# Optimization experiments

Hardware: AMD Instinct MI355X
Metric: run time of the kernel (lower is better)

The kernel has to match this reference:

```python
"""One inference step (prompt + sample groups) of a 2-layer hybrid autoregressive decoder.

Trunk: layer i uses token mixer (i mod 2): 0 -> gated DeltaNet (chunked gated delta rule with a
short causal conv on q/k/v and per-head decay), 1 -> causal multi-scale pooling mixer
(windows 2/4/8/16 on four channel groups). Every layer is followed by a dense SwiGLU FFN.
Each sub-layer: u = x*(1+scale)+shift (adaLN from conditioning c), x <- LayerNorm(alpha*x + gate*f(u)),
alpha = (2*DEPTH)^(1/4) (DeepNorm post-norm).

Inputs:
  x_prompt (BATCH, SEQ, D_MODEL), x_sample (DEC_BATCH, DEC_SEQ, D_MODEL)
  c_prompt (BATCH, D_MODEL), c_sample (DEC_BATCH, D_MODEL)
  state_gdn_S    (N_GDN_LAYERS, DEC_BATCH, GDN_NV, GDN_DK, GDN_DV)  recurrent delta-rule state
  state_gdn_conv (N_GDN_LAYERS, DEC_BATCH, CONV_W-1, CONV_DIM)       last q/k/v pre-conv rows
  state_pool     (N_POOL_LAYERS, DEC_BATCH, POOL_BUF, D_MODEL)       last 15 pooling-input rows
  weights (see setup_inputs)
Returns tuple:
  (y_prompt (BATCH, SEQ, D_MODEL),
   y_sample (DEC_BATCH, DEC_SEQ, D_MODEL),
   prompt_gdn_S    (N_GDN_LAYERS, BATCH, GDN_NV, GDN_DK, GDN_DV),
   prompt_gdn_conv (N_GDN_LAYERS, BATCH, CONV_W-1, CONV_DIM),
   prompt_pool     (N_POOL_LAYERS, BATCH, POOL_BUF, D_MODEL),
   sample_gdn_S    (N_GDN_LAYERS, DEC_BATCH, GDN_NV, GDN_DK, GDN_DV),
   sample_gdn_conv (N_GDN_LAYERS, DEC_BATCH, CONV_W-1, CONV_DIM),
   sample_pool     (N_POOL_LAYERS, DEC_BATCH, POOL_BUF, D_MODEL))
"""
import jax, jax.numpy as jnp
from jax import lax

D_MODEL = 1024
BATCH = 8
SEQ = 2048
DEPTH = 2
DEC_BATCH = 128
DEC_SEQ = 1
PAST_LEN = 16384

N_MIXERS = 2
N_GDN_LAYERS = (DEPTH + 1) // 2
N_POOL_LAYERS = DEPTH // 2
GDN_NK = 8
GDN_NV = 16
GDN_DK = 128
GDN_DV = 128
KEY_DIM = GDN_NK * GDN_DK
VALUE_DIM = GDN_NV * GDN_DV
CONV_W = 4
CONV_DIM = 2 * KEY_DIM + VALUE_DIM
IN_DIM = CONV_DIM + VALUE_DIM + 2 * GDN_NV
CHUNK = 64
POOL_WINDOWS = (2, 4, 8, 16)
POOL_GROUPS = len(POOL_WINDOWS)
POOL_G = D_MODEL // POOL_GROUPS
POOL_BUF = max(POOL_WINDOWS) - 1
D_FF = ((8 * D_MODEL + 3 * 256 - 1) // (3 * 256)) * 256
DN_ALPHA = (2 * DEPTH) ** 0.25
DN_BETA = (8 * DEPTH) ** -0.25
LN_EPS = 1e-5
NORM_EPS = 1e-6


F32 = jnp.float32


def layer_norm(x, g, b):
    xf = x.astype(F32)
    mu = jnp.mean(xf, -1, keepdims=True)
    var = jnp.mean(jnp.square(xf - mu), -1, keepdims=True)
    return ((xf - mu) * lax.rsqrt(var + LN_EPS) * g.astype(F32) + b.astype(F32)).astype(x.dtype)


def l2norm(x):
    return x * lax.rsqrt(jnp.sum(jnp.square(x), -1, keepdims=True) + NORM_EPS)


def causal_conv(qkv, prev, w):
    L = qkv.shape[1]
    ext = jnp.concatenate([prev.astype(qkv.dtype), qkv], axis=1)
    y = sum(ext[:, j:j + L] * w[j] for j in range(CONV_W))
    return jax.nn.silu(y), ext[:, L:]


def gated_delta_rule(q, k, v, g, beta, S0):
    """Chunked (WY) form of S_t = a_t S_{t-1} + beta_t k_t (v_t - a_t S_{t-1}^T k_t)^T, o_t = S_t^T q_t.
    Exactly per-token causal. q,k (B,H,L,DK), v (B,H,L,DV), g/beta (B,H,L), S0 (B,H,DK,DV)."""
    B, H, L, DK = q.shape
    DV = v.shape[-1]
    C = min(CHUNK, L)
    pad = (-L) % C
    if pad:
        pw = lambda t: jnp.pad(t, [(0, 0), (0, 0), (0, pad)] + [(0, 0)] * (t.ndim - 3))
        q, k, v, g, beta = pw(q), pw(k), pw(v), pw(g), pw(beta)
    N = (L + pad) // C
    q = q.reshape(B, H, N, C, DK)
    k = k.reshape(B, H, N, C, DK)
    v = v.reshape(B, H, N, C, DV)
    beta = beta.reshape(B, H, N, C)
    g = jnp.cumsum(g.reshape(B, H, N, C), axis=-1)
    tri = jnp.tril(jnp.ones((C, C), bool))
    strict = jnp.tril(jnp.ones((C, C), bool), -1)
    decay = jnp.exp(jnp.where(tri, g[..., :, None] - g[..., None, :], -jnp.inf))
    kb = k * beta[..., None]
    A = jnp.where(strict, jnp.einsum('bhncd,bhnsd->bhncs', kb, k) * decay, 0.0)
    lhs = A + jnp.eye(C, dtype=F32)
    rhs = jnp.concatenate([v * beta[..., None], kb * jnp.exp(g)[..., None]], axis=-1)
    sol = lax.linalg.triangular_solve(lhs, rhs, left_side=True, lower=True)
    value, k_cum = sol[..., :DV], sol[..., DV:]
    attn_local = jnp.where(tri, jnp.einsum('bhncd,bhnsd->bhncs', q, k) * decay, 0.0)
    q_dec = q * jnp.exp(g)[..., None]
    k_dec = k * jnp.exp(g[..., -1:] - g)[..., None]
    g_last = jnp.exp(g[..., -1])

    def step(S, inp):
        qd, kc, val, al, kd, gl = inp
        v_new = val - jnp.einsum('bhcd,bhde->bhce', kc, S)
        o = jnp.einsum('bhcd,bhde->bhce', qd, S) + jnp.einsum('bhcs,bhse->bhce', al, v_new)
        S = S * gl[..., None, None] + jnp.einsum('bhcd,bhce->bhde', kd, v_new)
        return S, o

    mv = lambda t: jnp.moveaxis(t, 2, 0)
    S, o = lax.scan(step, S0, (mv(q_dec), mv(k_cum), mv(value), mv(attn_local), mv(k_dec), mv(g_last)))
    o = jnp.moveaxis(o, 0, 2).reshape(B, H, N * C, DV)[:, :, :L]
    return o, S


def gdn_mixer(u, S0, conv0, w_in, conv_w, A_log, dt_bias, norm_w, w_out):
    B, L, _ = u.shape
    proj = jnp.einsum('bld,de->ble', u, w_in)
    qkv = proj[..., :CONV_DIM]
    z = proj[..., CONV_DIM:CONV_DIM + VALUE_DIM]
    b = proj[..., CONV_DIM + VALUE_DIM:CONV_DIM + VALUE_DIM + GDN_NV]
    a = proj[..., CONV_DIM + VALUE_DIM + GDN_NV:]
    y, conv_new = causal_conv(qkv, conv0, conv_w)
    y = y.astype(F32)
    rep = GDN_NV // GDN_NK
    q = l2norm(y[..., :KEY_DIM].reshape(B, L, GDN_NK, GDN_DK))
    k = l2norm(y[..., KEY_DIM:2 * KEY_DIM].reshape(B, L, GDN_NK, GDN_DK))
    q = jnp.repeat(q, rep, axis=2) * (GDN_DK ** -0.5)
    k = jnp.repeat(k, rep, axis=2)
    v = y[..., 2 * KEY_DIM:].reshape(B, L, GDN_NV, GDN_DV)
    beta = jax.nn.sigmoid(b.astype(F32))
    g = -jnp.exp(A_log.astype(F32)) * jax.nn.softplus(a.astype(F32) + dt_bias.astype(F32))
    th = lambda t: jnp.swapaxes(t, 1, 2)
    o, S = gated_delta_rule(th(q), th(k), th(v), th(g), th(beta), S0.astype(F32))
    o = jnp.swapaxes(o, 1, 2)
    o = o * lax.rsqrt(jnp.mean(jnp.square(o), -1, keepdims=True) + NORM_EPS) * norm_w.astype(F32)
    o = o * jax.nn.silu(z.reshape(B, L, GDN_NV, GDN_DV).astype(F32))
    out = jnp.einsum('blv,vd->bld', o.reshape(B, L, VALUE_DIM).astype(u.dtype), w_out)
    return out, S.astype(S0.dtype), conv_new.astype(conv0.dtype)


def pool_mixer(u, prev, pos0, w_pool, pool_scale):
    B, L, D = u.shape
    uf = u.astype(F32)
    ext = jnp.concatenate([prev.astype(F32), uf], axis=1)
    cs = jnp.concatenate([jnp.zeros((B, 1, D), F32), jnp.cumsum(ext, axis=1)], axis=1)
    end = cs[:, POOL_BUF + 1:]
    pos = pos0 + jnp.arange(L)
    means = []
    for gi, w in enumerate(POOL_WINDOWS):
        sl = slice(gi * POOL_G, (gi + 1) * POOL_G)
        start = cs[:, POOL_BUF + 1 - w:POOL_BUF + 1 - w + L, sl]
        cnt = jnp.minimum(pos + 1, w).astype(F32)[None, :, None]
        means.append((end[..., sl] - start) / cnt)
    pooled = jnp.concatenate(means, axis=-1) - uf
    h = jnp.einsum('blgc,gce->blge', pooled.reshape(B, L, POOL_GROUPS, POOL_G), w_pool.astype(F32))
    h = h.reshape(B, L, D) * pool_scale.astype(F32)
    return h.astype(u.dtype), ext[:, L:].astype(prev.dtype)


def swiglu(u, w_up, w_down):
    h = jnp.einsum('bld,df->blf', u, w_up)
    gt, up = h[..., :D_FF], h[..., D_FF:]
    return jnp.einsum('blf,fd->bld', jax.nn.silu(gt) * up, w_down)


def run_group(x, c, gdn_S, gdn_conv, pool_buf, pos0, ada_w, ada_b, ln_g, ln_b,
              gdn_w_in, gdn_conv_w, gdn_A_log, gdn_dt_bias, gdn_norm_w, gdn_w_out,
              pool_w, pool_scale, ffn_w_up, ffn_w_down):
    mod = jnp.einsum('bd,lde->lbe', jax.nn.silu(c), ada_w) + ada_b[:, None, :]
    y = x
    new_S, new_conv, new_pool = [], [], []
    for i in range(DEPTH):
        sh_m, sc_m, ga_m, sh_f, sc_f, ga_f = jnp.split(mod[i][:, None, :], 6, axis=-1)
        u = y * (1 + sc_m) + sh_m
        j = i // N_MIXERS
        if i % N_MIXERS == 0:
            h, S, cv = gdn_mixer(u, gdn_S[j], gdn_conv[j], gdn_w_in[j], gdn_conv_w[j], gdn_A_log[j],
                                 gdn_dt_bias[j], gdn_norm_w[j], gdn_w_out[j])
            new_S.append(S)
            new_conv.append(cv)
        else:
            h, pb = pool_mixer(u, pool_buf[j], pos0, pool_w[j], pool_scale[j])
            new_pool.append(pb)
        y = layer_norm(DN_ALPHA * y + ga_m * h, ln_g[i, 0], ln_b[i, 0])
        u = y * (1 + sc_f) + sh_f
        y = layer_norm(DN_ALPHA * y + ga_f * swiglu(u, ffn_w_up[i], ffn_w_down[i]), ln_g[i, 1], ln_b[i, 1])
    return y, jnp.stack(new_S), jnp.stack(new_conv), jnp.stack(new_pool)


def setup_inputs(seed: int = 0) -> dict:
    key = jax.random.key(seed)
    ks = jax.random.split(key, 24)
    nrm = lambda k, s, sc: jax.random.normal(k, s, F32) * sc
    D = D_MODEL
    ada_b = jnp.concatenate([
        nrm(ks[5], (DEPTH, 2 * D), 0.02),
        1.0 + nrm(ks[6], (DEPTH, D), 0.02),
        nrm(ks[7], (DEPTH, 2 * D), 0.02),
        1.0 + nrm(ks[8], (DEPTH, D), 0.02)], axis=-1)
    w_in = nrm(ks[9], (N_GDN_LAYERS, D, IN_DIM), D ** -0.5)
    v_cols = (jnp.arange(IN_DIM) >= 2 * KEY_DIM) & (jnp.arange(IN_DIM) < CONV_DIM)
    w_in = w_in * jnp.where(v_cols, DN_BETA, 1.0)
    return {
        "x_prompt": nrm(ks[0], (BATCH, SEQ, D), 1.0),
        "x_sample": nrm(ks[1], (DEC_BATCH, DEC_SEQ, D), 1.0),
        "c_prompt": nrm(ks[2], (BATCH, D), 1.0),
        "c_sample": nrm(ks[3], (DEC_BATCH, D), 1.0),
        "state_gdn_S": nrm(ks[4], (N_GDN_LAYERS, DEC_BATCH, GDN_NV, GDN_DK, GDN_DV), 0.1),
        "state_gdn_conv": nrm(ks[10], (N_GDN_LAYERS, DEC_BATCH, CONV_W - 1, CONV_DIM), 1.0),
        "state_pool": nrm(ks[11], (N_POOL_LAYERS, DEC_BATCH, POOL_BUF, D), 1.0),
        "ada_w": nrm(ks[12], (DEPTH, D, 6 * D), 0.1 * D ** -0.5),
        "ada_b": ada_b,
        "ln_g": 1.0 + nrm(ks[13], (DEPTH, 2, D), 0.02),
        "ln_b": nrm(ks[14], (DEPTH, 2, D), 0.02),
        "gdn_w_in": w_in,
        "gdn_conv_w": nrm(ks[15], (N_GDN_LAYERS, CONV_W, CONV_DIM), CONV_W ** -0.5),
        "gdn_A_log": jnp.log(jax.random.uniform(ks[16], (N_GDN_LAYERS, GDN_NV), F32, 1.0, 16.0)),
        "gdn_dt_bias": nrm(ks[17], (N_GDN_LAYERS, GDN_NV), 0.1),
        "gdn_norm_w": 1.0 + nrm(ks[18], (N_GDN_LAYERS, GDN_DV), 0.02),
        "gdn_w_out": nrm(ks[19], (N_GDN_LAYERS, VALUE_DIM, D), DN_BETA * VALUE_DIM ** -0.5),
        "pool_w": nrm(ks[20], (N_POOL_LAYERS, POOL_GROUPS, POOL_G, POOL_G), DN_BETA * POOL_G ** -0.5),
        "pool_scale": 1.0 + nrm(ks[21], (N_POOL_LAYERS, D), 0.02),
        "ffn_w_up": nrm(ks[22], (DEPTH, D, 2 * D_FF), D ** -0.5),
        "ffn_w_down": nrm(ks[23], (DEPTH, D_FF, D), DN_BETA * D_FF ** -0.5),
    }


def reference(x_prompt, x_sample, c_prompt, c_sample, state_gdn_S, state_gdn_conv, state_pool,
              ada_w, ada_b, ln_g, ln_b, gdn_w_in, gdn_conv_w, gdn_A_log, gdn_dt_bias, gdn_norm_w,
              gdn_w_out, pool_w, pool_scale, ffn_w_up, ffn_w_down):
    B = x_prompt.shape[0]
    dt = x_prompt.dtype
    zS = jnp.zeros((N_GDN_LAYERS, B, GDN_NV, GDN_DK, GDN_DV), dt)
    zC = jnp.zeros((N_GDN_LAYERS, B, CONV_W - 1, CONV_DIM), dt)
    zP = jnp.zeros((N_POOL_LAYERS, B, POOL_BUF, D_MODEL), dt)
    y_prompt, p_S, p_conv, p_pool = run_group(
        x_prompt, c_prompt, zS, zC, zP, 0, ada_w, ada_b, ln_g, ln_b, gdn_w_in, gdn_conv_w,
        gdn_A_log, gdn_dt_bias, gdn_norm_w, gdn_w_out, pool_w, pool_scale, ffn_w_up, ffn_w_down)
    y_sample, s_S, s_conv, s_pool = run_group(
        x_sample, c_sample, state_gdn_S, state_gdn_conv, state_pool, PAST_LEN, ada_w, ada_b, ln_g, ln_b,
        gdn_w_in, gdn_conv_w, gdn_A_log, gdn_dt_bias, gdn_norm_w, gdn_w_out, pool_w, pool_scale,
        ffn_w_up, ffn_w_down)
    return (y_prompt, y_sample, p_S, p_conv, p_pool, s_S, s_conv, s_pool)
```

## Files before the change

### kernel.hip

```cpp
#include <hip/hip_runtime.h>
#include <hip/hip_cooperative_groups.h>
#include <cstdio>
namespace cg = cooperative_groups;

#define LAS __attribute__((address_space(3)))
#define DI __device__ __forceinline__
typedef unsigned short bf16_t;
typedef short bf16x8 __attribute__((ext_vector_type(8)));
typedef float f32x4 __attribute__((ext_vector_type(4)));
typedef float f32x2 __attribute__((ext_vector_type(2)));
typedef unsigned u32x4 __attribute__((ext_vector_type(4)));
typedef unsigned u32x2 __attribute__((ext_vector_type(2)));
typedef __bf16 bf2_t __attribute__((ext_vector_type(2)));

constexpr int D = 1024, TP = 16384, TS = 128, TT = TP + TS, MP = 16640, NBC = 136, SEQ = 2048;
constexpr int NPROJ = 6144, INPAD = 6400, INDIM = 6176, DFF = 2816, CONVD = 4096;
constexpr float DN_ALPHA = 1.4142135623730951f;
constexpr int NTHR = 512;
constexpr int LDS_BYTES = 147456;

constexpr size_t WS_WT_IN = 0;
constexpr size_t WS_WT_OUT = WS_WT_IN + (size_t)INPAD * 1024 * 2;
constexpr size_t WS_WT_UP = WS_WT_OUT + (size_t)1024 * 2048 * 2;
constexpr size_t WS_WT_DOWN = WS_WT_UP + (size_t)2 * 5632 * 1024 * 2;
constexpr size_t WS_WT_POOL = WS_WT_DOWN + (size_t)2 * 1024 * DFF * 2;
constexpr size_t WS_MOD = WS_WT_POOL + (size_t)4 * 256 * 256 * 2;
constexpr size_t WS_BA = WS_MOD + (size_t)2 * NBC * 6144 * 4;
constexpr size_t WS_GC = WS_BA + (size_t)MP * 32 * 4;
constexpr size_t WS_SSQ = WS_GC + (size_t)TP * 16 * 4;
constexpr size_t WS_U = WS_SSQ + (size_t)TP * 16 * 4 * 4;
constexpr size_t WS_PROJ = WS_U + (size_t)MP * 1024 * 2;
constexpr size_t WS_Q = WS_PROJ + (size_t)MP * NPROJ * 2;
constexpr size_t WS_KT = WS_Q + (size_t)TP * 1024 * 2;
constexpr size_t WS_KCUM = WS_KT + (size_t)TP * 1024 * 2;
constexpr size_t WS_VALT = WS_KCUM + (size_t)TP * 2048 * 2;
constexpr size_t WS_END = WS_VALT + (size_t)TP * 2048 * 2;
constexpr size_t WS_R = WS_Q;
static_assert(WS_END <= (size_t)536870912, "workspace");
static_assert((size_t)MP * 1024 * 4 <= WS_END - WS_Q, "R alias");

constexpr size_t O_Y = 0;
constexpr size_t O_PS = (size_t)TT * 1024;
constexpr size_t O_PCONV = O_PS + (size_t)8 * 16 * 16384;
constexpr size_t O_PPOOL = O_PCONV + (size_t)8 * 3 * CONVD;
constexpr size_t O_SS = O_PPOOL + (size_t)8 * 15 * 1024;
constexpr size_t O_SCONV = O_SS + (size_t)128 * 16 * 16384;
constexpr size_t O_SPOOL = O_SCONV + (size_t)128 * 3 * CONVD;

struct Params {
    const float *x_prompt, *x_sample, *c_prompt, *c_sample, *st_S, *st_conv, *st_pool, *ada_w, *ada_b, *ln_g, *ln_b;
    const float *w_in, *conv_w, *A_log, *dt_bias, *norm_w, *w_out, *pool_w, *pool_scale, *w_up, *w_down;
    float* out; unsigned char* ws; int ph_lo, ph_hi;
};

DI unsigned pk2(float a, float b) { f32x2 v = {a, b}; bf2_t r = __builtin_convertvector(v, bf2_t); return __builtin_bit_cast(unsigned, r); }
DI float bflo(unsigned u) { return __uint_as_float(u << 16); }
DI float bfhi(unsigned u) { return __uint_as_float(u & 0xffff0000u); }
DI float silu_f(float x) { return x / (1.f + __expf(-x)); }
DI float sigmoid_f(float x) { return 1.f / (1.f + __expf(-x)); }
DI float softplus_f(float x) { return fmaxf(x, 0.f) + log1pf(__expf(-fabsf(x))); }
DI u32x4 pack8(const float* f) { u32x4 w; w.x = pk2(f[0], f[1]); w.y = pk2(f[2], f[3]); w.z = pk2(f[4], f[5]); w.w = pk2(f[6], f[7]); return w; }
DI void unpack8(u32x4 w, float* f) { f[0] = bflo(w.x); f[1] = bfhi(w.x); f[2] = bflo(w.y); f[3] = bfhi(w.y); f[4] = bflo(w.z); f[5] = bfhi(w.z); f[6] = bflo(w.w); f[7] = bfhi(w.w); }
DI int batch_of(int row) { return row < TP ? (row >> 11) : (8 + row - TP); }
#define MFMA16(a, b, c) __builtin_amdgcn_mfma_f32_16x16x32_bf16((a), (b), (c), 0, 0, 0)

namespace pg8 {
constexpr int BM = 256, BK = 64, HALF = 128, HTB = HALF * BK * 2, STAGE_BYTES = 8 * HTB, NXCD = 8, WGM = 8;
DI int lds_byte(int r, int c) { const int st = (r >> 4) * 2 + (c >> 5), rr = r & 15, cc = c & 31, ob = rr * 64 + cc * 2; return st * 1024 + (ob ^ (((ob >> 9) & 1) << 5)); }
DI void stage_rc(int b, int& R, int& C) { const int st = b / 1024, sb = b % 1024, swz = sb ^ (((sb >> 9) & 1) << 5); R = (st >> 1) * 16 + swz / 64; C = (st & 1) * 32 + (swz % 64) / 2; }
DI int perm32(int rho) { const int n = rho >> 4, i = rho & 15; return 8 * (i >> 2) + 4 * n + (i & 3); }
struct Unit { int pm, pn; };
struct Gemm { const bf16_t* A; const bf16_t* Bt; int lda, ldb, K; int a_pn_off; };
struct StaticOrder {
    int nM, nN, nwg, G, c;
    DI void init(int M, int N, int G_, int c_) { nM = M / BM; nN = N / BM; nwg = nM * nN; G = G_; c = c_; }
    DI bool next(int i, Unit& u) const {
        const long L = (long)i * G + c; if (L >= nwg) return false;
        int wgid = (int)L; { const int q = nwg / NXCD, r = nwg % NXCD, xcd = wgid % NXCD, off = wgid / NXCD; wgid = (xcd < r ? xcd * (q + 1) : r * (q + 1) + (xcd - r) * q) + off; }
        const int nig = WGM * nN, gid = wgid / nig, fm = gid * WGM, gsz = (nM - fm) < WGM ? (nM - fm) : WGM;
        u.pm = fm + ((wgid % nig) % gsz); u.pn = (wgid % nig) / gsz; return true;
    }
};
template <class Epi>
DI void gemm_phase(LAS unsigned char* lds, const Gemm g, const StaticOrder& S, const Epi& E) {
    const int tid = threadIdx.x, wid = __builtin_amdgcn_readfirstlane(tid >> 6), lane = tid & 63, wr = wid >> 2, wc = wid & 3, fr = lane & 15, fq = lane >> 4;
    const int K = g.K, nt = K / BK;
    unsigned voffA[2], voffB[2];
#pragma unroll
    for (int i = 0; i < 2; ++i) { int R, C; stage_rc(tid * 16 + i * 8192, R, C); const int Rb = Epi::PERM ? ((R & ~31) + perm32(R & 31)) : R;
        voffA[i] = (unsigned)(R * g.lda + C) * 2u; voffB[i] = (unsigned)(Rb * g.ldb + C) * 2u; }
    const size_t kstep = (size_t)(BK * 2);
    const size_t hA = (size_t)HALF * g.lda * 2, hB = (size_t)HALF * g.ldb * 2;
    const unsigned ldsw = (unsigned)wid * 1024u;
    const int aoff = lds_byte(wr * 64 + fr, fq * 8), boff = lds_byte(wc * 32 + fr, fq * 8);
#define PG8_SA(b, h) (((b) * 2 + (h)) * HTB)
#define PG8_SB(b, h) ((4 + (b) * 2 + (h)) * HTB)
#define PG8_STAGE(bufoff, gbase, voff) do { _Pragma("unroll") for (int _i = 0; _i < 2; ++_i) \
        __builtin_amdgcn_global_load_lds((const unsigned*)((const char*)(gbase) + (voff)[_i]), (LAS unsigned*)(lds + (bufoff) + ldsw + _i * 8192), 16, 0, 0); } while (0)
#define PG8_LDA(dst, b, h) do { _Pragma("unroll") for (int m = 0; m < 4; ++m) _Pragma("unroll") for (int k = 0; k < 2; ++k) dst[m][k] = *(const LAS bf16x8*)(lds + PG8_SA(b, h) + aoff + m * 2048 + k * 1024); } while (0)
#define PG8_LDB(dst, b, h) do { _Pragma("unroll") for (int n = 0; n < 2; ++n) _Pragma("unroll") for (int k = 0; k < 2; ++k) dst[n][k] = *(const LAS bf16x8*)(lds + PG8_SB(b, h) + boff + n * 2048 + k * 1024); } while (0)
#define PG8_MMA(ai, bj, At, Bt) do { __builtin_amdgcn_s_setprio(1); _Pragma("unroll") for (int m = 0; m < 4; ++m) _Pragma("unroll") for (int n = 0; n < 2; ++n) _Pragma("unroll") for (int k = 0; k < 2; ++k) \
        acc[ai][bj][m][n] = __builtin_amdgcn_mfma_f32_16x16x32_bf16(Bt[n][k], At[m][k], acc[ai][bj][m][n], 0, 0, 0); __builtin_amdgcn_s_setprio(0); } while (0)
#define PG8_WAIT_V(n) asm volatile("s_waitcnt vmcnt(" #n ")" ::: "memory")
#define PG8_WAIT_L(n) asm volatile("s_waitcnt lgkmcnt(" #n ")" ::: "memory")
#define PG8_BAR __builtin_amdgcn_s_barrier()
#define PG8_SCHED __builtin_amdgcn_sched_barrier(0)
    Unit cur, nxt; int ui = 0;
    if (!S.next(0, cur)) return;
    f32x4 acc[2][2][4][2];
#pragma unroll
    for (int a = 0; a < 2; ++a)
#pragma unroll
        for (int b = 0; b < 2; ++b)
#pragma unroll
            for (int m = 0; m < 4; ++m)
#pragma unroll
                for (int n = 0; n < 2; ++n) acc[a][b][m][n] = (f32x4){0.f, 0.f, 0.f, 0.f};
    bf16x8 At[4][2], B0[2][2], B1[2][2];
    const char* cA = (const char*)g.A + (size_t)cur.pm * 2 * hA + (size_t)cur.pn * g.a_pn_off; const char* cB = (const char*)g.Bt + (size_t)cur.pn * 2 * hB;
    PG8_STAGE(PG8_SB(0, 0), cB, voffB); PG8_STAGE(PG8_SB(0, 1), cB + hB, voffB); PG8_STAGE(PG8_SA(0, 0), cA, voffA); PG8_STAGE(PG8_SA(0, 1), cA + hA, voffA);
    if (wr == 1) PG8_BAR;
    PG8_WAIT_V(2); PG8_BAR;
    PG8_STAGE(PG8_SB(1, 0), cB + kstep, voffB); PG8_STAGE(PG8_SA(1, 0), cA + kstep, voffA); PG8_STAGE(PG8_SB(1, 1), cB + hB + kstep, voffB);
    PG8_WAIT_V(6); PG8_BAR;
    for (;;) {
        const bool has_next = S.next(ui + 1, nxt);
        const char* nA = has_next ? (const char*)g.A + (size_t)nxt.pm * 2 * hA + (size_t)nxt.pn * g.a_pn_off : cA; const char* nB = has_next ? (const char*)g.Bt + (size_t)nxt.pn * 2 * hB : cB;
        for (int t = 0; t < nt; t += 2) {
            const bool last = (t == nt - 2);
            const char* a1 = cA + (size_t)(t + 1) * kstep;
            const char* a2 = last ? nA : cA + (size_t)(t + 2) * kstep; const char* b2 = last ? nB : cB + (size_t)(t + 2) * kstep;
            const char* a3 = a2 + kstep; const char* b3 = b2 + kstep;
            PG8_LDB(B0, 0, 0); PG8_LDB(B1, 0, 1); PG8_SCHED; PG8_LDA(At, 0, 0); PG8_STAGE(PG8_SA(1, 1), a1 + hA, voffA);
            PG8_WAIT_V(8); PG8_WAIT_L(0); PG8_BAR; PG8_MMA(0, 0, At, B0); PG8_MMA(0, 1, At, B1); PG8_BAR; PG8_SCHED;
            PG8_LDA(At, 0, 1); PG8_STAGE(PG8_SB(0, 0), b2, voffB); PG8_STAGE(PG8_SB(0, 1), b2 + hB, voffB); PG8_STAGE(PG8_SA(0, 0), a2, voffA);
            PG8_WAIT_V(8); PG8_WAIT_L(0); PG8_BAR; PG8_MMA(1, 0, At, B0); PG8_MMA(1, 1, At, B1); PG8_BAR; PG8_SCHED;
            PG8_LDB(B0, 1, 0); PG8_LDB(B1, 1, 1); PG8_SCHED; PG8_LDA(At, 1, 0); PG8_STAGE(PG8_SA(0, 1), a2 + hA, voffA);
            PG8_WAIT_V(8); PG8_WAIT_L(0); PG8_BAR; PG8_MMA(0, 0, At, B0); PG8_MMA(0, 1, At, B1); PG8_BAR; PG8_SCHED;
            PG8_LDA(At, 1, 1); PG8_STAGE(PG8_SB(1, 0), b3, voffB); PG8_STAGE(PG8_SB(1, 1), b3 + hB, voffB); PG8_STAGE(PG8_SA(1, 0), a3, voffA);
            PG8_WAIT_V(8); PG8_WAIT_L(0); PG8_BAR; PG8_MMA(1, 0, At, B0); PG8_MMA(1, 1, At, B1); PG8_BAR; PG8_SCHED;
        }
        if (wr == 0) PG8_BAR;
        E(acc, cur, wr, wc, fr, fq);
        if (!has_next) break;
#pragma unroll
        for (int a = 0; a < 2; ++a)
#pragma unroll
            for (int b = 0; b < 2; ++b)
#pragma unroll
                for (int m = 0; m < 4; ++m)
#pragma unroll
                    for (int n = 0; n < 2; ++n) acc[a][b][m][n] = (f32x4){0.f, 0.f, 0.f, 0.f};
        cur = nxt; cA = nA; cB = nB; ++ui;
        if (wr == 1) PG8_BAR;
    }
    PG8_WAIT_V(0);
    PG8_BAR;
#undef PG8_SA
#undef PG8_SB
#undef PG8_STAGE
#undef PG8_LDA
#undef PG8_LDB
#undef PG8_MMA
#undef PG8_WAIT_V
#undef PG8_WAIT_L
#undef PG8_BAR
#undef PG8_SCHED
}

struct EpiInProj {
    static constexpr bool PERM = true;
    bf16_t* proj; float* ba;
    DI void operator()(const f32x4 (&acc)[2][2][4][2], const Unit& u, int wr, int wc, int fr, int fq) const {
        const int row0 = u.pm * BM + wr * 64 + fr;
        if (u.pn < 24) {
            const int col0 = u.pn * BM + wc * 32 + 8 * fq;
#pragma unroll
            for (int ai = 0; ai < 2; ++ai)
#pragma unroll
                for (int m = 0; m < 4; ++m) { bf16_t* rowp = proj + (size_t)(row0 + ai * HALF + m * 16) * NPROJ + col0;
#pragma unroll
                    for (int bj = 0; bj < 2; ++bj) { const f32x4 v0 = acc[ai][bj][m][0], v1 = acc[ai][bj][m][1];
                        u32x4 w; w.x = pk2(v0[0], v0[1]); w.y = pk2(v0[2], v0[3]); w.z = pk2(v1[0], v1[1]); w.w = pk2(v1[2], v1[3]);
                        *(u32x4*)(rowp + bj * HALF) = w; } }
        } else if (wc == 0) {
#pragma unroll
            for (int ai = 0; ai < 2; ++ai)
#pragma unroll
                for (int m = 0; m < 4; ++m) { float* rowp = ba + (size_t)(row0 + ai * HALF + m * 16) * 32 + 8 * fq;
                    *(f32x4*)(rowp) = acc[ai][0][m][0]; *(f32x4*)(rowp + 4) = acc[ai][0][m][1]; }
        }
    }
};
struct EpiRes {
    static constexpr bool PERM = false;
    const float* res_p; const float* res_s;
    const float* gate;
    const float* cscale; float* R;
    DI void operator()(const f32x4 (&acc)[2][2][4][2], const Unit& u, int wr, int wc, int fr, int fq) const {
        const int row0 = u.pm * BM + wr * 64 + fr, col0 = u.pn * BM + wc * 32 + 4 * fq;
        f32x4 cs[2][2];
#pragma unroll
        for (int bj = 0; bj < 2; ++bj)
#pragma unroll
            for (int n = 0; n < 2; ++n) cs[bj][n] = cscale ? *(const f32x4*)(cscale + col0 + bj * HALF + n * 16) : (f32x4){1.f, 1.f, 1.f, 1.f};
#pragma unroll
        for (int ai = 0; ai < 2; ++ai)
#pragma unroll
            for (int m = 0; m < 4; ++m) { const int row = row0 + ai * HALF + m * 16;
                if (row < TT) {
                    const float* rp = (row < TP ? res_p + (size_t)row * D : res_s + (size_t)(row - TP) * D) + col0;
                    const float* gp = gate + (size_t)batch_of(row) * 6144 + col0;
                    float* op = R + (size_t)row * D + col0;
#pragma unroll
                    for (int bj = 0; bj < 2; ++bj)
#pragma unroll
                        for (int n = 0; n < 2; ++n) { const f32x4 rv = *(const f32x4*)(rp + bj * HALF + n * 16), gv = *(const f32x4*)(gp + bj * HALF + n * 16);
                            *(f32x4*)(op + bj * HALF + n * 16) = rv * DN_ALPHA + gv * (acc[ai][bj][m][n] * cs[bj][n]); }
                } }
    }
};
struct EpiSwiGLU {
    static constexpr bool PERM = true;
    bf16_t* H;
    DI void operator()(const f32x4 (&acc)[2][2][4][2], const Unit& u, int wr, int wc, int fr, int fq) const {
        const int row0 = u.pm * BM + wr * 64 + fr, col0 = u.pn * HALF + wc * 32 + 8 * fq;
#pragma unroll
        for (int ai = 0; ai < 2; ++ai)
#pragma unroll
            for (int m = 0; m < 4; ++m) { float h[8];
#pragma unroll
                for (int n = 0; n < 2; ++n)
#pragma unroll
                    for (int j = 0; j < 4; ++j) h[n * 4 + j] = silu_f(acc[ai][0][m][n][j]) * acc[ai][1][m][n][j];
                *(u32x4*)(H + (size_t)(row0 + ai * HALF + m * 16) * DFF + col0) = pack8(h); }
    }
};
}

DI void transpose_tile(const float* __restrict__ src, int N, int k0, int n0, bf16_t* __restrict__ dst, int ldd, int drow0, LAS float* tile, int tid) {
#pragma unroll
    for (int i = 0; i < 2; ++i) { const int kr = (tid >> 4) + 32 * i, c4 = (tid & 15) * 4; f32x4 v = {0.f, 0.f, 0.f, 0.f};
        if (n0 + c4 < N) v = *(const f32x4*)(src + (size_t)(k0 + kr) * N + n0 + c4);
        LAS float* t = tile + kr * 65 + c4; t[0] = v[0]; t[1] = v[1]; t[2] = v[2]; t[3] = v[3]; }
    __syncthreads();
    const int n = tid >> 3, kc = (tid & 7) * 8; float f[8];
#pragma unroll
    for (int i = 0; i < 8; ++i) f[i] = tile[(kc + i) * 65 + n];
    *(u32x4*)(dst + (size_t)(drow0 + n) * ldd + k0 + kc) = pack8(f);
    __syncthreads();
}
DI void mod_item(const Params& p, int item, LAS unsigned char* lds, int tid) {
    const int l = item / 96, nb = item % 96, n0 = nb * 64;
    const int w = tid >> 6, lane = tid & 63, cgp = w & 1, ks = w >> 1, fr = lane & 15, fq = lane >> 4;
    const float* W = p.ada_w + (size_t)l * 1024 * 6144 + n0 + 32 * cgp + 2 * fr;
    f32x4 acc[9][2];
#pragma unroll
    for (int mb = 0; mb < 9; ++mb) { acc[mb][0] = (f32x4){0.f, 0.f, 0.f, 0.f}; acc[mb][1] = (f32x4){0.f, 0.f, 0.f, 0.f}; }
    for (int st = 0; st < 8; ++st) {
        const int k0 = ks * 256 + st * 32 + fq * 8;
        f32x2 wv[8];
#pragma unroll
        for (int i = 0; i < 8; ++i) wv[i] = *(const f32x2*)(W + (size_t)(k0 + i) * 6144);
        u32x4 t0, t1; t0.x = pk2(wv[0].x, wv[1].x); t0.y = pk2(wv[2].x, wv[3].x); t0.z = pk2(wv[4].x, wv[5].x); t0.w = pk2(wv[6].x, wv[7].x);
        t1.x = pk2(wv[0].y, wv[1].y); t1.y = pk2(wv[2].y, wv[3].y); t1.z = pk2(wv[4].y, wv[5].y); t1.w = pk2(wv[6].y, wv[7].y);
        const bf16x8 b0 = __builtin_bit_cast(bf16x8, t0), b1 = __builtin_bit_cast(bf16x8, t1);
#pragma unroll
        for (int mb = 0; mb < 9; ++mb) { const int row = 16 * mb + fr; u32x4 aw = {0u, 0u, 0u, 0u};
            if (row < NBC) { const float* cp = (row < 8 ? p.c_prompt + (size_t)row * D : p.c_sample + (size_t)(row - 8) * D) + k0;
                const f32x4 c0 = *(const f32x4*)cp, c1 = *(const f32x4*)(cp + 4);
                aw.x = pk2(silu_f(c0[0]), silu_f(c0[1])); aw.y = pk2(silu_f(c0[2]), silu_f(c0[3])); aw.z = pk2(silu_f(c1[0]), silu_f(c1[1])); aw.w = pk2(silu_f(c1[2]), silu_f(c1[3])); }
            const bf16x8 a = __builtin_bit_cast(bf16x8, aw);
            acc[mb][0] = MFMA16(a, b0, acc[mb][0]); acc[mb][1] = MFMA16(a, b1, acc[mb][1]); }
    }
    LAS f32x4* red = (LAS f32x4*)lds;
    if (ks > 0) {
#pragma unroll
        for (int mb = 0; mb < 9; ++mb)
#pragma unroll
            for (int e = 0; e < 2; ++e) red[((((ks - 1) * 2 + cgp) * 9 + mb) * 2 + e) * 64 + lane] = acc[mb][e];
    }
    __syncthreads();
    if (ks == 0) {
        float* mod = (float*)(p.ws + WS_MOD);
#pragma unroll
        for (int mb = 0; mb < 9; ++mb) {
#pragma unroll
            for (int e = 0; e < 2; ++e)
#pragma unroll
                for (int s = 0; s < 3; ++s) acc[mb][e] += red[(((s * 2 + cgp) * 9 + mb) * 2 + e) * 64 + lane];
            const int col = n0 + 32 * cgp + 2 * fr; const f32x2 bb = *(const f32x2*)(p.ada_b + (size_t)l * 6144 + col);
#pragma unroll
            for (int r = 0; r < 4; ++r) { const int row = 16 * mb + 4 * fq + r;
                if (row < NBC) { f32x2 o = {acc[mb][0][r] + bb.x, acc[mb][1][r] + bb.y}; *(f32x2*)(mod + ((size_t)(l * NBC + row)) * 6144 + col) = o; } }
        }
    }
    __syncthreads();
}
DI void phase0(const Params& p, LAS unsigned char* lds) {
    const int tid = threadIdx.x, G = gridDim.x, bx = blockIdx.x;
    for (int it = bx; it < 192; it += G) mod_item(p, it, lds, tid);
    LAS float* tile = (LAS float*)lds;
    for (int t = bx; t < 6352; t += G) {
        const float* src; int N, k0, n0, ldd, drow0; bf16_t* dst;
        if (t < 1552) { const int kt = t % 16, nt = t / 16; src = p.w_in; N = INDIM; k0 = 64 * kt; n0 = 64 * nt; dst = (bf16_t*)(p.ws + WS_WT_IN); ldd = 1024; drow0 = n0; }
        else if (t < 2064) { const int q = t - 1552, kt = q % 32, nt = q / 32; src = p.w_out; N = 1024; k0 = 64 * kt; n0 = 64 * nt; dst = (bf16_t*)(p.ws + WS_WT_OUT); ldd = 2048; drow0 = n0; }
        else if (t < 4880) { const int q = t - 2064, l = q / 1408, r = q % 1408, kt = r % 16, nt = r / 16; src = p.w_up + (size_t)l * 1024 * 5632; N = 5632; k0 = 64 * kt; n0 = 64 * nt;
            dst = (bf16_t*)(p.ws + WS_WT_UP) + (size_t)l * 5632 * 1024; ldd = 1024;
            drow0 = n0 < DFF ? 256 * (n0 / 128) + (n0 % 128) : 256 * ((n0 - DFF) / 128) + 128 + ((n0 - DFF) % 128); }
        else if (t < 6288) { const int q = t - 4880, l = q / 704, r = q % 704, kt = r % 44, nt = r / 44; src = p.w_down + (size_t)l * DFF * 1024; N = 1024; k0 = 64 * kt; n0 = 64 * nt;
            dst = (bf16_t*)(p.ws + WS_WT_DOWN) + (size_t)l * 1024 * DFF; ldd = DFF; drow0 = n0; }
        else { const int q = t - 6288, g = q / 16, r = q % 16, kt = r % 4, nt = r / 4; src = p.pool_w + (size_t)g * 65536; N = 256; k0 = 64 * kt; n0 = 64 * nt;
            dst = (bf16_t*)(p.ws + WS_WT_POOL) + (size_t)g * 65536; ldd = 256; drow0 = n0; }
        transpose_tile(src, N, k0, n0, dst, ldd, drow0, tile, tid);
    }
    { u32x4* z = (u32x4*)((bf16_t*)(p.ws + WS_WT_IN) + (size_t)6208 * 1024); const u32x4 zz = {0u, 0u, 0u, 0u};
      for (int i = bx * NTHR + tid; i < 192 * 1024 / 8; i += G * NTHR) z[i] = zz; }
}

DI void phase_u0(const Params& p) {
    const float* mod = (const float*)(p.ws + WS_MOD); bf16_t* U = (bf16_t*)(p.ws + WS_U);
    for (int i = blockIdx.x * NTHR + threadIdx.x; i < MP * 128; i += gridDim.x * NTHR) {
        const int row = i >> 7, c = (i & 127) * 8; float o[8];
        if (row < TT) { const float* xp = (row < TP ? p.x_prompt + (size_t)row * D : p.x_sample + (size_t)(row - TP) * D) + c; const float* mp = mod + (size_t)batch_of(row) * 6144 + c;
            const f32x4 x0 = *(const f32x4*)xp, x1 = *(const f32x4*)(xp + 4), h0 = *(const f32x4*)mp, h1 = *(const f32x4*)(mp + 4), s0 = *(const f32x4*)(mp + 1024), s1 = *(const f32x4*)(mp + 1028);
#pragma unroll
            for (int j = 0; j < 4; ++j) { o[j] = x0[j] * (1.f + s0[j]) + h0[j]; o[4 + j] = x1[j] * (1.f + s1[j]) + h1[j]; }
        } else {
#pragma unroll
            for (int j = 0; j < 8; ++j) o[j] = 0.f; }
        *(u32x4*)(U + (size_t)row * D + c) = pack8(o);
    }
}

template <int MODE>
DI void phase_ln(const Params& p, const float* g, const float* bb, const float* modsh  ) {
    const float* R = (const float*)(p.ws + WS_R); float* Y = p.out + O_Y; bf16_t* U = (bf16_t*)(p.ws + WS_U);
    const int lane = threadIdx.x & 63, w = threadIdx.x >> 6;
    for (int row = blockIdx.x * 8 + w; row < TT; row += gridDim.x * 8) {
        f32x4 x[4]; float s = 0.f;
#pragma unroll
        for (int i = 0; i < 4; ++i) { x[i] = *(const f32x4*)(R + (size_t)row * D + i * 256 + lane * 4); s += (x[i][0] + x[i][1]) + (x[i][2] + x[i][3]); }
#pragma unroll
        for (int o = 32; o >= 1; o >>= 1) s += __shfl_xor(s, o);
        const float mu = s * (1.f / 1024.f); float q = 0.f;
#pragma unroll
        for (int i = 0; i < 4; ++i) { x[i] = x[i] - mu; q += (x[i][0] * x[i][0] + x[i][1] * x[i][1]) + (x[i][2] * x[i][2] + x[i][3] * x[i][3]); }
#pragma unroll
        for (int o = 32; o >= 1; o >>= 1) q += __shfl_xor(q, o);
        const float rstd = rsqrtf(q * (1.f / 1024.f) + 1e-5f);
        const float* mp = MODE ? modsh + (size_t)batch_of(row) * 6144 : nullptr;
#pragma unroll
        for (int i = 0; i < 4; ++i) { const int c = i * 256 + lane * 4; const f32x4 gv = *(const f32x4*)(g + c), bv = *(const f32x4*)(bb + c);
            const f32x4 y = x[i] * rstd * gv + bv; *(f32x4*)(Y + (size_t)row * D + c) = y;
            if (MODE) { const f32x4 sh = *(const f32x4*)(mp + c), sc = *(const f32x4*)(mp + 1024 + c); const f32x4 u = y * (sc + 1.f) + sh;
                u32x2 wv; wv.x = pk2(u[0], u[1]); wv.y = pk2(u[2], u[3]); *(u32x2*)(U + (size_t)row * D + c) = wv; } }
    }
}

DI void phase_pool(const Params& p) {
    const float* Y = p.out + O_Y; const float* mod = (const float*)(p.ws + WS_MOD) + (size_t)NBC * 6144;
    bf16_t* U = (bf16_t*)(p.ws + WS_U);
    const int tid = threadIdx.x, c = tid * 2, gi = c >> 8, w = 2 << gi;
    for (int it = blockIdx.x; it < 256; it += gridDim.x) {
        const int b = it >> 5, t0 = (it & 31) * 64, rb = b * SEQ;
        const f32x2 sh = *(const f32x2*)(mod + (size_t)b * 6144 + c), sc = *(const f32x2*)(mod + (size_t)b * 6144 + 1024 + c);
        f32x2 sum = {0.f, 0.f};
        for (int j = 1; j < w; ++j) { const int t = t0 - j; if (t >= 0) { const f32x2 y = *(const f32x2*)(Y + (size_t)(rb + t) * D + c); sum += y * (sc + 1.f) + sh; } }
        for (int t = t0; t < t0 + 64; ++t) {
            const f32x2 y = *(const f32x2*)(Y + (size_t)(rb + t) * D + c); const f32x2 u = y * (sc + 1.f) + sh; sum += u;
            const float cnt = (float)(t + 1 < w ? t + 1 : w); const f32x2 pl = sum / cnt - u;
            *(unsigned*)(U + (size_t)(rb + t) * D + c) = pk2(pl.x, pl.y);
            if (t >= SEQ - 15) *(f32x2*)(p.out + O_PPOOL + ((size_t)b * 15 + (t - (SEQ - 15))) * D + c) = u;
            const int tl = t - w + 1; if (tl >= 0) { const f32x2 yl = *(const f32x2*)(Y + (size_t)(rb + tl) * D + c); sum -= yl * (sc + 1.f) + sh; }
        }
    }
    for (int sb = blockIdx.x; sb < TS; sb += gridDim.x) {
        const int b = 8 + sb, row = TP + sb;
        const f32x2 sh = *(const f32x2*)(mod + (size_t)b * 6144 + c), sc = *(const f32x2*)(mod + (size_t)b * 6144 + 1024 + c);
        const f32x2 y = *(const f32x2*)(Y + (size_t)row * D + c); const f32x2 u = y * (sc + 1.f) + sh; f32x2 sum = u;
        const float* pv = p.st_pool + (size_t)sb * 15 * D + c;
        for (int j = 1; j < w; ++j) sum += *(const f32x2*)(pv + (size_t)(15 - j) * D);
        const f32x2 pl = sum / (float)w - u; *(unsigned*)(U + (size_t)row * D + c) = pk2(pl.x, pl.y);
        float* so = p.out + O_SPOOL + (size_t)sb * 15 * D + c;
        for (int j = 0; j < 14; ++j) *(f32x2*)(so + (size_t)j * D) = *(const f32x2*)(pv + (size_t)(j + 1) * D);
        *(f32x2*)(so + (size_t)14 * D) = u;
    }
}

DI void prep_item(const Params& p, int item, LAS unsigned char* lds) {
    const int tid = threadIdx.x, lane = tid & 63, w = tid >> 6;
    const int b = item >> 8, hk = (item >> 5) & 7, n = item & 31, t0 = n * 64, R0 = b * SEQ + t0;
    const bf16_t* proj = (const bf16_t*)(p.ws + WS_PROJ); const float* ba = (const float*)(p.ws + WS_BA);
    LAS bf16_t* QL = (LAS bf16_t*)lds; LAS bf16_t* KL = (LAS bf16_t*)(lds + 17408); LAS bf16_t* KTL = (LAS bf16_t*)(lds + 34816); LAS bf16_t* VTL = (LAS bf16_t*)(lds + 53248);
    LAS float* NL = (LAS float*)(lds + 90112); LAS float* GCL = (LAS float*)(lds + 122880); LAS float* BL = (LAS float*)(lds + 123392); LAS float* SCL = (LAS float*)(lds + 123904);
    {
        const int tg = w, cgi = lane;
        const int cls = cgi < 16 ? 0 : (cgi < 32 ? 1 : 2);
        const int col = cls == 0 ? hk * 128 + cgi * 8 : (cls == 1 ? 1024 + hk * 128 + (cgi - 16) * 8 : 2048 + hk * 256 + (cgi - 32) * 8);
        float y[8][8];
#pragma unroll
        for (int tt = 0; tt < 8; ++tt)
#pragma unroll
            for (int cc = 0; cc < 8; ++cc) y[tt][cc] = 0.f;
        float wj[4][8];
#pragma unroll
        for (int j = 0; j < 4; ++j) { const f32x4 a = *(const f32x4*)(p.conv_w + (size_t)j * CONVD + col), c2 = *(const f32x4*)(p.conv_w + (size_t)j * CONVD + col + 4);
#pragma unroll
            for (int cc = 0; cc < 4; ++cc) { wj[j][cc] = a[cc]; wj[j][4 + cc] = c2[cc]; } }
#pragma unroll
        for (int i = 0; i < 11; ++i) {
            const int t = t0 + 8 * tg - 3 + i; float x[8];
            if (t >= 0) { const u32x4 v = *(const u32x4*)(proj + (size_t)(b * SEQ + t) * NPROJ + col); unpack8(v, x); }
            else {
#pragma unroll
                for (int cc = 0; cc < 8; ++cc) x[cc] = 0.f; }
#pragma unroll
            for (int j = 0; j < 4; ++j) { const int tt = i - j; if (tt >= 0 && tt < 8) {
#pragma unroll
                    for (int cc = 0; cc < 8; ++cc) y[tt][cc] += wj[j][cc] * x[cc]; } }
        }
#pragma unroll
        for (int tt = 0; tt < 8; ++tt) { float ss = 0.f;
#pragma unroll
            for (int cc = 0; cc < 8; ++cc) { y[tt][cc] = silu_f(y[tt][cc]); ss += y[tt][cc] * y[tt][cc]; }
            ss += __shfl_xor(ss, 1); ss += __shfl_xor(ss, 2); ss += __shfl_xor(ss, 4); ss += __shfl_xor(ss, 8);
            if (cls < 2) { const float sc = rsqrtf(ss + 1e-6f) * (cls == 0 ? 0.08838834764831845f : 1.f);
#pragma unroll
                for (int cc = 0; cc < 8; ++cc) y[tt][cc] *= sc; } }
        if (cls == 0) { bf16_t* Qg = (bf16_t*)(p.ws + WS_Q) + ((size_t)(b * 8 + hk) * SEQ + t0 + 8 * tg) * 128 + cgi * 8;
#pragma unroll
            for (int tt = 0; tt < 8; ++tt) { const u32x4 v = pack8(y[tt]); *(LAS u32x4*)(QL + (8 * tg + tt) * 136 + cgi * 8) = v; *(u32x4*)(Qg + (size_t)tt * 128) = v; } }
        else {
            if (cls == 1) {
#pragma unroll
                for (int tt = 0; tt < 8; ++tt) *(LAS u32x4*)(KL + (8 * tg + tt) * 136 + (cgi - 16) * 8) = pack8(y[tt]); }
            LAS bf16_t* TL = cls == 1 ? KTL + (cgi - 16) * 8 * 72 : VTL + (cgi - 32) * 8 * 72;
            bf16_t* KTg = (bf16_t*)(p.ws + WS_KT) + ((size_t)((b * 8 + hk) * 32 + n) * 128 + (cgi - 16) * 8) * 64 + 8 * tg;
#pragma unroll
            for (int cc = 0; cc < 8; ++cc) { float tcol[8];
#pragma unroll
                for (int tt = 0; tt < 8; ++tt) tcol[tt] = y[tt][cc];
                const u32x4 v = pack8(tcol); *(LAS u32x4*)(TL + cc * 72 + 8 * tg) = v;
                if (cls == 1) *(u32x4*)(KTg + (size_t)cc * 64) = v; }
        }
        if (w < 2) { const int e = w, h = 2 * hk + e, row = R0 + lane;
            const float bv = ba[(size_t)row * 32 + h], av = ba[(size_t)row * 32 + 16 + h];
            const float beta = sigmoid_f(bv); float g = -__expf(p.A_log[h]) * softplus_f(av + p.dt_bias[h]);
#pragma unroll
            for (int o = 1; o < 64; o <<= 1) { const float t = __shfl_up(g, o); if (lane >= o) g += t; }
            GCL[e * 64 + lane] = g; BL[e * 64 + lane] = beta; SCL[(e * 2 + 0) * 64 + lane] = beta; SCL[(e * 2 + 1) * 64 + lane] = beta * __expf(g);
            ((float*)(p.ws + WS_GC))[(size_t)(b * 16 + h) * SEQ + t0 + lane] = g; }
    }
    __syncthreads();
    {
        const int fr = lane & 15, fq = lane >> 4;
        for (int q = w; q < 32; q += 8) {
            const int type = q >> 4, jt = (q >> 2) & 3, it = q & 3;
            f32x4 c = {0.f, 0.f, 0.f, 0.f};
            if (it >= jt) { const LAS bf16_t* XL = type ? QL : KL;
#pragma unroll
                for (int ks = 0; ks < 4; ++ks) { const bf16x8 a = *(const LAS bf16x8*)(KL + (16 * jt + fr) * 136 + 32 * ks + fq * 8), bb = *(const LAS bf16x8*)(XL + (16 * it + fr) * 136 + 32 * ks + fq * 8);
                    c = MFMA16(a, bb, c); } }
            const int i = 16 * it + fr, j0 = 16 * jt + 4 * fq;
#pragma unroll
            for (int e = 0; e < 2; ++e) { const float gi = GCL[e * 64 + i], bi = BL[e * 64 + i]; f32x4 o;
#pragma unroll
                for (int r = 0; r < 4; ++r) { const int j = j0 + r; const float dec = __expf(gi - GCL[e * 64 + j]);
                    o[r] = type ? (i >= j ? c[r] * dec : 0.f) : (i > j ? bi * c[r] * dec : 0.f); }
                if (type == 0) *(LAS f32x4*)(NL + (e * 64 + i) * 64 + j0) = o;
                else { bf16_t* at = (bf16_t*)(p.ws + WS_U) + ((size_t)((b * 16 + 2 * hk + e) * 32 + n) * 64 + i) * 64 + j0; u32x2 wv; wv.x = pk2(o[0], o[1]); wv.y = pk2(o[2], o[3]); *(u32x2*)at = wv; } }
        }
    }
    __syncthreads();
    {
        const int e = w >> 2, part = w & 3, h = 2 * hk + e;
        const LAS bf16_t* src = part < 2 ? VTL + (e * 128 + part * 64 + lane) * 72 : KTL + ((part - 2) * 64 + lane) * 72;
        const LAS float* sc = SCL + (e * 2 + (part >> 1)) * 64; const LAS float* Ne = NL + e * 4096;
        float X[64];
#pragma unroll
        for (int k = 0; k < 8; ++k) { const u32x4 v = *(const LAS u32x4*)(src + 8 * k); float f[8]; unpack8(v, f); const f32x4 s0 = *(const LAS f32x4*)(sc + 8 * k), s1 = *(const LAS f32x4*)(sc + 8 * k + 4);
#pragma unroll
            for (int j = 0; j < 4; ++j) { X[8 * k + j] = f[j] * s0[j]; X[8 * k + 4 + j] = f[4 + j] * s1[j]; } }
#pragma unroll
        for (int i = 1; i < 64; ++i) { float a0 = 0.f, a1 = 0.f;
#pragma unroll
            for (int j4 = 0; j4 < (i + 3) / 4; ++j4) { const f32x4 nv = *(const LAS f32x4*)(Ne + i * 64 + 4 * j4);
#pragma unroll
                for (int r = 0; r < 4; ++r) if (4 * j4 + r < i) { if (r & 1) a1 += nv[r] * X[4 * j4 + r]; else a0 += nv[r] * X[4 * j4 + r]; } }
            X[i] -= a0 + a1; }
        if (part < 2) { bf16_t* vt = (bf16_t*)(p.ws + WS_VALT) + ((size_t)((b * 16 + h) * 32 + n) * 128 + part * 64 + lane) * 64;
#pragma unroll
            for (int k = 0; k < 8; ++k) *(u32x4*)(vt + 8 * k) = pack8(X + 8 * k); }
        else { bf16_t* kc = (bf16_t*)(p.ws + WS_KCUM) + ((size_t)(b * 16 + h) * SEQ + t0) * 128 + (part - 2) * 64 + lane;
#pragma unroll
            for (int i = 0; i < 64; ++i) kc[(size_t)i * 128] = (bf16_t)(pk2(X[i], 0.f) & 0xffffu); }
    }
    __syncthreads();
}
DI void phase_prep(const Params& p, LAS unsigned char* lds) {
    for (int it = blockIdx.x; it < 2048; it += gridDim.x) prep_item(p, it, lds);
    const bf16_t* proj = (const bf16_t*)(p.ws + WS_PROJ);
    for (int i = blockIdx.x * NTHR + threadIdx.x; i < 8 * 3 * 512; i += gridDim.x * NTHR) { const int c = (i & 511) * 8, bj = i >> 9, b = bj / 3, j = bj % 3;
        const u32x4 v = *(const u32x4*)(proj + (size_t)(b * SEQ + SEQ - 3 + j) * NPROJ + c); float f[8]; unpack8(v, f);
        float* o = p.out + O_PCONV + (size_t)bj * CONVD + c; *(f32x4*)o = (f32x4){f[0], f[1], f[2], f[3]}; *(f32x4*)(o + 4) = (f32x4){f[4], f[5], f[6], f[7]}; }
}

DI bf16x8 ld2x4(const bf16_t* p0) { const u32x2 a = *(const u32x2*)p0, b = *(const u32x2*)(p0 + 16); u32x4 w = {a.x, a.y, b.x, b.y}; return __builtin_bit_cast(bf16x8, w); }
DI bf16x8 packB(const f32x4& lo, const f32x4& hi) { u32x4 w = {pk2(lo[0], lo[1]), pk2(lo[2], lo[3]), pk2(hi[0], hi[1]), pk2(hi[2], hi[3])}; return __builtin_bit_cast(bf16x8, w); }
DI void scan_bh(const Params& p, int bh) {
    const int tid = threadIdx.x, lane = tid & 63, w = tid >> 6, fr = lane & 15, fq = lane >> 4;
    const int b = bh >> 4, h = bh & 15, hk = h >> 1;
    bf16_t* OG = (bf16_t*)(p.out);
    float* SSQ = (float*)(p.ws + WS_SSQ);
    if (w < 4) {
        const int dv0 = 32 * w;
        f32x4 S[8][2];
#pragma unroll
        for (int kb = 0; kb < 8; ++kb) { S[kb][0] = (f32x4){0.f, 0.f, 0.f, 0.f}; S[kb][1] = (f32x4){0.f, 0.f, 0.f, 0.f}; }
        for (int n = 0; n < 32; ++n) {
            const bf16_t* KC = (const bf16_t*)(p.ws + WS_KCUM) + ((size_t)bh * SEQ + n * 64) * 128;
            const bf16_t* QQ = (const bf16_t*)(p.ws + WS_Q) + ((size_t)(b * 8 + hk) * SEQ + n * 64) * 128;
            const bf16_t* AT = (const bf16_t*)(p.ws + WS_U) + (size_t)(bh * 32 + n) * 4096;
            const bf16_t* KTp = (const bf16_t*)(p.ws + WS_KT) + (size_t)((b * 8 + hk) * 32 + n) * 8192;
            const bf16_t* VT = (const bf16_t*)(p.ws + WS_VALT) + (size_t)(bh * 32 + n) * 8192;
            const float* gcp = (const float*)(p.ws + WS_GC) + (size_t)bh * SEQ + n * 64;
            const float gl = gcp[63], egl = __expf(gl);
            bf16x8 Sb[4][2];
#pragma unroll
            for (int ks = 0; ks < 4; ++ks) { Sb[ks][0] = packB(S[2 * ks][0], S[2 * ks + 1][0]); Sb[ks][1] = packB(S[2 * ks][1], S[2 * ks + 1][1]); }
            u32x2 vb[4][2], vs[4][2];
#pragma unroll
            for (int mt = 0; mt < 4; ++mt) {
                f32x4 pa = {0.f, 0.f, 0.f, 0.f}, pb = pa, qa = pa, qb = pa;
#pragma unroll
                for (int ks = 0; ks < 4; ++ks) { const bf16x8 ak = ld2x4(KC + (size_t)(16 * mt + fr) * 128 + 32 * ks + 4 * fq), aq = ld2x4(QQ + (size_t)(16 * mt + fr) * 128 + 32 * ks + 4 * fq);
                    pa = MFMA16(ak, Sb[ks][0], pa); pb = MFMA16(ak, Sb[ks][1], pb); qa = MFMA16(aq, Sb[ks][0], qa); qb = MFMA16(aq, Sb[ks][1], qb); }
                const u32x2 v0 = *(const u32x2*)(VT + (size_t)(dv0 + fr) * 64 + 16 * mt + 4 * fq), v1 = *(const u32x2*)(VT + (size_t)(dv0 + 16 + fr) * 64 + 16 * mt + 4 * fq);
                const f32x4 vn0 = (f32x4){bflo(v0.x), bfhi(v0.x), bflo(v0.y), bfhi(v0.y)} - pa, vn1 = (f32x4){bflo(v1.x), bfhi(v1.x), bflo(v1.y), bfhi(v1.y)} - pb;
                const f32x4 gcr = *(const f32x4*)(gcp + 16 * mt + 4 * fq);
                f32x4 eg, dd;
#pragma unroll
                for (int r = 0; r < 4; ++r) { eg[r] = __expf(gcr[r]); dd[r] = __expf(gl - gcr[r]); }
                vb[mt][0] = (u32x2){pk2(vn0[0], vn0[1]), pk2(vn0[2], vn0[3])}; vb[mt][1] = (u32x2){pk2(vn1[0], vn1[1]), pk2(vn1[2], vn1[3])};
                { const f32x4 s0 = vn0 * dd, s1 = vn1 * dd; vs[mt][0] = (u32x2){pk2(s0[0], s0[1]), pk2(s0[2], s0[3])}; vs[mt][1] = (u32x2){pk2(s1[0], s1[1]), pk2(s1[2], s1[3])}; }
                f32x4 o0 = qa * eg, o1 = qb * eg;
#pragma unroll
                for (int kk = 0; kk < 2; ++kk) if (2 * kk <= mt) { const bf16x8 aa = ld2x4(AT + (size_t)(16 * mt + fr) * 64 + 32 * kk + 4 * fq);
                    const u32x2 z2 = {0u, 0u}; const u32x2 h0 = (2 * kk + 1 <= mt) ? vb[2 * kk + 1][0] : z2, h1 = (2 * kk + 1 <= mt) ? vb[2 * kk + 1][1] : z2;
                    const u32x4 w0 = {vb[2 * kk][0].x, vb[2 * kk][0].y, h0.x, h0.y}, w1 = {vb[2 * kk][1].x, vb[2 * kk][1].y, h1.x, h1.y};
                    o0 = MFMA16(aa, __builtin_bit_cast(bf16x8, w0), o0); o1 = MFMA16(aa, __builtin_bit_cast(bf16x8, w1), o1); }
                f32x4 sq = o0 * o0 + o1 * o1;
#pragma unroll
                for (int r = 0; r < 4; ++r) { float sx = sq[r]; sx += __shfl_xor(sx, 1); sx += __shfl_xor(sx, 2); sx += __shfl_xor(sx, 4); sx += __shfl_xor(sx, 8); sq[r] = sx; }
#pragma unroll
                for (int r = 0; r < 4; ++r) { const size_t row = (size_t)b * SEQ + n * 64 + 16 * mt + 4 * fq + r; bf16_t* op = OG + row * 2048 + h * 128 + dv0 + fr;
                    op[0] = (bf16_t)(pk2(o0[r], 0.f) & 0xffffu); op[16] = (bf16_t)(pk2(o1[r], 0.f) & 0xffffu);
                    if (fr == 0) SSQ[(row * 16 + h) * 4 + w] = sq[r]; }
            }
            bf16x8 Vs[2][2];
#pragma unroll
            for (int kk = 0; kk < 2; ++kk)
#pragma unroll
                for (int ct = 0; ct < 2; ++ct) { const u32x4 wv = {vs[2 * kk][ct].x, vs[2 * kk][ct].y, vs[2 * kk + 1][ct].x, vs[2 * kk + 1][ct].y}; Vs[kk][ct] = __builtin_bit_cast(bf16x8, wv); }
#pragma unroll
            for (int kb = 0; kb < 8; ++kb) { S[kb][0] *= egl; S[kb][1] *= egl;
#pragma unroll
                for (int kk = 0; kk < 2; ++kk) { const bf16x8 aa = ld2x4(KTp + (size_t)(16 * kb + fr) * 64 + 32 * kk + 4 * fq);
                    S[kb][0] = MFMA16(aa, Vs[kk][0], S[kb][0]); S[kb][1] = MFMA16(aa, Vs[kk][1], S[kb][1]); } }
        }
        float* ps = p.out + O_PS + (size_t)bh * 16384;
#pragma unroll
        for (int kb = 0; kb < 8; ++kb)
#pragma unroll
            for (int r = 0; r < 4; ++r) { ps[(size_t)(16 * kb + 4 * fq + r) * 128 + dv0 + fr] = S[kb][0][r]; ps[(size_t)(16 * kb + 4 * fq + r) * 128 + dv0 + 16 + fr] = S[kb][1][r]; }
    }
    __threadfence();
    __syncthreads();
    const bf16_t* proj = (const bf16_t*)(p.ws + WS_PROJ);
    for (int idx = tid; idx < SEQ * 16; idx += NTHR) { const int t = idx >> 4, c8 = (idx & 15) * 8; const size_t row = (size_t)b * SEQ + t;
        bf16_t* op = OG + row * 2048 + h * 128 + c8; float o[8], z[8]; unpack8(*(const u32x4*)op, o); unpack8(*(const u32x4*)(proj + row * NPROJ + 4096 + h * 128 + c8), z);
        const f32x4 sp = *(const f32x4*)(SSQ + (row * 16 + h) * 4); const float rs = rsqrtf(((sp[0] + sp[1]) + (sp[2] + sp[3])) * (1.f / 128.f) + 1e-6f);
        const f32x4 n0 = *(const f32x4*)(p.norm_w + c8), n1 = *(const f32x4*)(p.norm_w + c8 + 4);
#pragma unroll
        for (int j = 0; j < 8; ++j) o[j] = o[j] * rs * (j < 4 ? n0[j] : n1[j - 4]) * silu_f(z[j]);
        *(u32x4*)op = pack8(o); }
}
DI void sample_item(const Params& p, int item, LAS float* sm, int gt  ) {
    const int sb = item >> 4, h = item & 15, hk = h >> 1, row = TP + sb;
    const bf16_t* proj = (const bf16_t*)(p.ws + WS_PROJ) + (size_t)row * NPROJ; const float* ba = (const float*)(p.ws + WS_BA) + (size_t)row * 32;
    const float* cs = p.st_conv + (size_t)sb * 3 * CONVD;
    LAS float* qv = sm; LAS float* kv = sm + 128; LAS float* vv = sm + 256; LAS float* red = sm + 384;
    LAS float* part = sm + 400;
    {
        const int c = gt < 128 ? hk * 128 + gt : 1024 + hk * 128 + (gt - 128);
        const float cur = bflo((unsigned)proj[c]); const float x0 = cs[c], x1 = cs[CONVD + c], x2 = cs[2 * CONVD + c];
        const float y = silu_f(p.conv_w[c] * x0 + p.conv_w[CONVD + c] * x1 + p.conv_w[2 * CONVD + c] * x2 + p.conv_w[3 * CONVD + c] * cur);
        sm[gt] = y;
        if ((h & 1) == 0) { float* so = p.out + O_SCONV + (size_t)sb * 3 * CONVD + c; so[0] = x1; so[CONVD] = x2; so[2 * CONVD] = cur; }
        if (gt < 128) { const int cv = 2048 + h * 128 + gt; const float cu = bflo((unsigned)proj[cv]); const float a0 = cs[cv], a1 = cs[CONVD + cv], a2 = cs[2 * CONVD + cv];
            vv[gt] = silu_f(p.conv_w[cv] * a0 + p.conv_w[CONVD + cv] * a1 + p.conv_w[2 * CONVD + cv] * a2 + p.conv_w[3 * CONVD + cv] * cu);
            float* so = p.out + O_SCONV + (size_t)sb * 3 * CONVD + cv; so[0] = a1; so[CONVD] = a2; so[2 * CONVD] = cu; }
    }
    __syncthreads();
    {
        const int gw = gt >> 6, l = gt & 63;
        if (gw < 3) { const float a0 = gw == 1 ? kv[l] : qv[l], a1 = gw == 1 ? kv[64 + l] : qv[64 + l], b0 = gw == 0 ? qv[l] : kv[l], b1 = gw == 0 ? qv[64 + l] : kv[64 + l];
            float s = a0 * b0 + a1 * b1;
#pragma unroll
            for (int o = 32; o >= 1; o >>= 1) s += __shfl_xor(s, o);
            if (l == 0) red[gw] = s; }
    }
    __syncthreads();
    const float qs = rsqrtf(red[0] + 1e-6f) * 0.08838834764831845f, ksc = rsqrtf(red[1] + 1e-6f), qk = red[2] * qs * ksc;
    const float beta = sigmoid_f(ba[h]), g = -__expf(p.A_log[h]) * softplus_f(ba[16 + h] + p.dt_bias[h]), eg = __expf(g);
    const int rg = gt >> 5, c4 = (gt & 31) * 4;
    const float* S0 = p.st_S + ((size_t)(sb * 16 + h) * 128 + rg * 16) * 128 + c4;
    f32x4 Sr[16]; f32x4 ks4 = {0.f, 0.f, 0.f, 0.f}, qs4 = ks4;
#pragma unroll
    for (int r = 0; r < 16; ++r) { Sr[r] = *(const f32x4*)(S0 + (size_t)r * 128); const float kr = kv[rg * 16 + r], qr = qv[rg * 16 + r]; ks4 += Sr[r] * kr; qs4 += Sr[r] * qr; }
    *(LAS f32x4*)(part + rg * 128 + c4) = ks4; *(LAS f32x4*)(part + 1024 + rg * 128 + c4) = qs4;
    __syncthreads();
    f32x4 kS = {0.f, 0.f, 0.f, 0.f}, qS = kS;
#pragma unroll
    for (int r = 0; r < 8; ++r) { kS += *(const LAS f32x4*)(part + r * 128 + c4); qS += *(const LAS f32x4*)(part + 1024 + r * 128 + c4); }
    kS *= ksc; qS *= qs;
    const f32x4 v4 = *(const LAS f32x4*)(vv + c4);
    const f32x4 vnew = (v4 - kS * eg) * beta;
    const f32x4 o4 = qS * eg + vnew * qk;
    float* S1 = p.out + O_SS + ((size_t)(sb * 16 + h) * 128 + rg * 16) * 128 + c4;
#pragma unroll
    for (int r = 0; r < 16; ++r) { const float kr = kv[rg * 16 + r] * ksc; *(f32x4*)(S1 + (size_t)r * 128) = Sr[r] * eg + vnew * kr; }
    if (rg == 0) {
        float s = (o4[0] * o4[0] + o4[1] * o4[1]) + (o4[2] * o4[2] + o4[3] * o4[3]);
#pragma unroll
        for (int o = 16; o >= 1; o >>= 1) s += __shfl_xor(s, o);
        const float rs = rsqrtf(s * (1.f / 128.f) + 1e-6f);
        const u32x2 zz = *(const u32x2*)(proj + 4096 + h * 128 + c4); const float z[4] = {bflo(zz.x), bfhi(zz.x), bflo(zz.y), bfhi(zz.y)};
        const f32x4 nw = *(const f32x4*)(p.norm_w + c4); float og[4];
#pragma unroll
        for (int j = 0; j < 4; ++j) og[j] = o4[j] * rs * nw[j] * silu_f(z[j]);
        u32x2 wv; wv.x = pk2(og[0], og[1]); wv.y = pk2(og[2], og[3]);
        *(u32x2*)((bf16_t*)p.out + (size_t)row * 2048 + h * 128 + c4) = wv;
    }
    __syncthreads();
}
DI void phase_scan(const Params& p, LAS unsigned char* lds) {
    const int G = gridDim.x, bx = blockIdx.x;
    const int half = G / 2 > 0 ? G / 2 : 1;
    if (bx < half) { for (int bh = bx; bh < 128; bh += half) { scan_bh(p, bh); __syncthreads(); } }
    if (bx >= half || G == 1) {
        const int nb = G == 1 ? 1 : G - half, me = G == 1 ? 0 : bx - half; const int grp = threadIdx.x >> 8, gt = threadIdx.x & 255;
        LAS float* sm = (LAS float*)lds + grp * 4096;
        for (int it = me * 2 + grp; it < 2048; it += nb * 2) sample_item(p, it, sm, gt);
    }
}

__global__ void __launch_bounds__(NTHR) mk_fwd(Params p_arg) {
    const Params& p = *(const Params*)__builtin_amdgcn_kernarg_segment_ptr();
    extern __shared__ __attribute__((aligned(16))) unsigned char lds_raw[];
    LAS unsigned char* lds = (LAS unsigned char*)lds_raw;
    cg::grid_group grid = cg::this_grid();
    const int G = gridDim.x, bx = blockIdx.x;
    const float* mod = (const float*)(p.ws + WS_MOD);
    bf16_t* U = (bf16_t*)(p.ws + WS_U); bf16_t* PROJ = (bf16_t*)(p.ws + WS_PROJ); bf16_t* H = PROJ; float* R = (float*)(p.ws + WS_R);
    const float* Y = p.out + O_Y;
#define SEAM(k) do { if ((k) + 1 < p.ph_hi) grid.sync(); } while (0)
#define IN(k) (p.ph_lo <= (k) && (k) < p.ph_hi)
    if (IN(0)) { phase0(p, lds); SEAM(0); }
    if (IN(1)) { phase_u0(p); SEAM(1); }
    if (IN(2)) { pg8::Gemm g{U, (const bf16_t*)(p.ws + WS_WT_IN), 1024, 1024, 1024, 0}; pg8::StaticOrder S; S.init(MP, INPAD, G, bx);
        pg8::EpiInProj E{PROJ, (float*)(p.ws + WS_BA)}; pg8::gemm_phase(lds, g, S, E); SEAM(2); }
    if (IN(3)) { phase_prep(p, lds); SEAM(3); }
    if (IN(4)) { phase_scan(p, lds); SEAM(4); }
    if (IN(5)) { pg8::Gemm g{(const bf16_t*)p.out, (const bf16_t*)(p.ws + WS_WT_OUT), 2048, 2048, 2048, 0}; pg8::StaticOrder S; S.init(MP, 1024, G, bx);
        pg8::EpiRes E{p.x_prompt, p.x_sample, mod + 2048, nullptr, R}; pg8::gemm_phase(lds, g, S, E); SEAM(5); }
    if (IN(6)) { phase_ln<1>(p, p.ln_g, p.ln_b, mod + 3072); SEAM(6); }
#pragma unroll
    for (int l = 0; l < 2; ++l) {
        const int pb = l == 0 ? 7 : 13;
        if (IN(pb)) { pg8::Gemm g{U, (const bf16_t*)(p.ws + WS_WT_UP) + (size_t)l * 5632 * 1024, 1024, 1024, 1024, 0}; pg8::StaticOrder S; S.init(MP, 5632, G, bx);
            pg8::EpiSwiGLU E{H}; pg8::gemm_phase(lds, g, S, E); SEAM(pb); }
        if (IN(pb + 1)) { pg8::Gemm g{H, (const bf16_t*)(p.ws + WS_WT_DOWN) + (size_t)l * 1024 * DFF, DFF, DFF, DFF, 0}; pg8::StaticOrder S; S.init(MP, 1024, G, bx);
            pg8::EpiRes E{Y, Y + (size_t)TP * D, mod + (size_t)l * NBC * 6144 + 5120, nullptr, R}; pg8::gemm_phase(lds, g, S, E); SEAM(pb + 1); }
        if (l == 0) {
            if (IN(9)) { phase_ln<0>(p, p.ln_g + 1024, p.ln_b + 1024, nullptr); SEAM(9); }
            if (IN(10)) { phase_pool(p); SEAM(10); }
            if (IN(11)) { pg8::Gemm g{U, (const bf16_t*)(p.ws + WS_WT_POOL), 1024, 256, 256, 512}; pg8::StaticOrder S; S.init(MP, 1024, G, bx);
                pg8::EpiRes E{Y, Y + (size_t)TP * D, mod + (size_t)NBC * 6144 + 2048, p.pool_scale, R}; pg8::gemm_phase(lds, g, S, E); SEAM(11); }
            if (IN(12)) { phase_ln<1>(p, p.ln_g + 2048, p.ln_b + 2048, mod + (size_t)NBC * 6144 + 3072); SEAM(12); }
        } else {
            if (IN(15)) { phase_ln<0>(p, p.ln_g + 3072, p.ln_b + 3072, nullptr); }
        }
    }
#undef SEAM
#undef IN
}

extern "C" void kernel_launch(void* const* d_in, const int* in_sizes, int n_in, void* d_out, int out_size, void* d_ws, size_t ws_size, hipStream_t stream) {
    static int grid = 0;
    if (grid == 0) {
        if (ws_size < WS_END) { fprintf(stderr, "kernel_launch: workspace too small: %zu < %zu\n", ws_size, (size_t)WS_END); grid = -1; return; }
        int dev = 0, cus = 0, per_cu = 0;
        hipGetDevice(&dev); hipDeviceGetAttribute(&cus, hipDeviceAttributeMultiprocessorCount, dev);
        if (hipFuncSetAttribute((const void*)mk_fwd, hipFuncAttributeMaxDynamicSharedMemorySize, LDS_BYTES) != hipSuccess) { fprintf(stderr, "kernel_launch: hipFuncSetAttribute failed\n"); grid = -1; return; }
        if (hipOccupancyMaxActiveBlocksPerMultiprocessor(&per_cu, (const void*)mk_fwd, NTHR, LDS_BYTES) != hipSuccess || per_cu < 1) { fprintf(stderr, "kernel_launch: occupancy query failed (%d)\n", per_cu); (void)hipGetLastError(); per_cu = 1; }
        grid = cus;
        fprintf(stderr, "kernel_launch: cus %d per_cu %d grid %d ws %zu\n", cus, per_cu, grid, ws_size);
    }
    if (grid < 0) return;
    Params p{};
    p.x_prompt = (const float*)d_in[0]; p.x_sample = (const float*)d_in[1]; p.c_prompt = (const float*)d_in[2]; p.c_sample = (const float*)d_in[3];
    p.st_S = (const float*)d_in[4]; p.st_conv = (const float*)d_in[5]; p.st_pool = (const float*)d_in[6]; p.ada_w = (const float*)d_in[7]; p.ada_b = (const float*)d_in[8];
    p.ln_g = (const float*)d_in[9]; p.ln_b = (const float*)d_in[10]; p.w_in = (const float*)d_in[11]; p.conv_w = (const float*)d_in[12]; p.A_log = (const float*)d_in[13];
    p.dt_bias = (const float*)d_in[14]; p.norm_w = (const float*)d_in[15]; p.w_out = (const float*)d_in[16]; p.pool_w = (const float*)d_in[17]; p.pool_scale = (const float*)d_in[18];
    p.w_up = (const float*)d_in[19]; p.w_down = (const float*)d_in[20];
    p.out = (float*)d_out; p.ws = (unsigned char*)d_ws; p.ph_lo = 0; p.ph_hi = 16;
    void* args[] = {&p};
    hipError_t e = hipLaunchCooperativeKernel((const void*)mk_fwd, dim3(grid), dim3(NTHR), args, LDS_BYTES, stream);
    if (e != hipSuccess) fprintf(stderr, "kernel_launch: cooperative launch failed: %s (grid %d)\n", hipGetErrorString(e), grid);
}
```

Baseline: 2.571 ms.

## Pipeline GDN chunk scan through LDS with producer warps and MFMA triangular solve

The chunk scan splits into producer waves that double-buffer the KCUM, Q, A and KT tiles into LDS, and consumer waves that run MFMA from LDS. The gated RMSNorm epilogue now runs inline instead of as a separate pass over the global output. The prep step replaces the per-lane scalar forward substitution with 16x16 block inverses and an MFMA-based blocked solve on bf16 N, and skips the masked-out upper-triangle tiles. Sample items load their state earlier, and an opaque threadIdx helper is added. LDS grows to 160 KB; the bf16 solve may cost some precision.

```diff
diff --git a/kernel.hip b/kernel.hip
--- a/kernel.hip
+++ b/kernel.hip
@@ -17,7 +17,7 @@
 constexpr int NPROJ = 6144, INPAD = 6400, INDIM = 6176, DFF = 2816, CONVD = 4096;
 constexpr float DN_ALPHA = 1.4142135623730951f;
 constexpr int NTHR = 512;
-constexpr int LDS_BYTES = 147456;
+constexpr int LDS_BYTES = 163840;
 
 constexpr size_t WS_WT_IN = 0;
 constexpr size_t WS_WT_OUT = WS_WT_IN + (size_t)INPAD * 1024 * 2;
@@ -61,6 +61,7 @@
 DI float softplus_f(float x) { return fmaxf(x, 0.f) + log1pf(__expf(-fabsf(x))); }
 DI u32x4 pack8(const float* f) { u32x4 w; w.x = pk2(f[0], f[1]); w.y = pk2(f[2], f[3]); w.z = pk2(f[4], f[5]); w.w = pk2(f[6], f[7]); return w; }
 DI void unpack8(u32x4 w, float* f) { f[0] = bflo(w.x); f[1] = bfhi(w.x); f[2] = bflo(w.y); f[3] = bfhi(w.y); f[4] = bflo(w.z); f[5] = bfhi(w.z); f[6] = bflo(w.w); f[7] = bfhi(w.w); }
+DI int otid() { int t = threadIdx.x; asm volatile("" : "+v"(t)); return t; }
 DI int batch_of(int row) { return row < TP ? (row >> 11) : (8 + row - TP); }
 #define MFMA16(a, b, c) __builtin_amdgcn_mfma_f32_16x16x32_bf16((a), (b), (c), 0, 0, 0)
 
@@ -83,7 +84,7 @@
 };
 template <class Epi>
 DI void gemm_phase(LAS unsigned char* lds, const Gemm g, const StaticOrder& S, const Epi& E) {
-    const int tid = threadIdx.x, wid = __builtin_amdgcn_readfirstlane(tid >> 6), lane = tid & 63, wr = wid >> 2, wc = wid & 3, fr = lane & 15, fq = lane >> 4;
+    const int tid = otid(), wid = __builtin_amdgcn_readfirstlane(tid >> 6), lane = tid & 63, wr = wid >> 2, wc = wid & 3, fr = lane & 15, fq = lane >> 4;
     const int K = g.K, nt = K / BK;
     unsigned voffA[2], voffB[2];
 #pragma unroll
@@ -298,7 +299,7 @@
     __syncthreads();
 }
 DI void phase0(const Params& p, LAS unsigned char* lds) {
-    const int tid = threadIdx.x, G = gridDim.x, bx = blockIdx.x;
+    const int tid = otid(), G = gridDim.x, bx = blockIdx.x;
     for (int it = bx; it < 192; it += G) mod_item(p, it, lds, tid);
     LAS float* tile = (LAS float*)lds;
     for (int t = bx; t < 6352; t += G) {
@@ -320,7 +321,8 @@
 
 DI void phase_u0(const Params& p) {
     const float* mod = (const float*)(p.ws + WS_MOD); bf16_t* U = (bf16_t*)(p.ws + WS_U);
-    for (int i = blockIdx.x * NTHR + threadIdx.x; i < MP * 128; i += gridDim.x * NTHR) {
+    const int tid0 = otid();
+    for (int i = blockIdx.x * NTHR + tid0; i < MP * 128; i += gridDim.x * NTHR) {
         const int row = i >> 7, c = (i & 127) * 8; float o[8];
         if (row < TT) { const float* xp = (row < TP ? p.x_prompt + (size_t)row * D : p.x_sample + (size_t)(row - TP) * D) + c; const float* mp = mod + (size_t)batch_of(row) * 6144 + c;
             const f32x4 x0 = *(const f32x4*)xp, x1 = *(const f32x4*)(xp + 4), h0 = *(const f32x4*)mp, h1 = *(const f32x4*)(mp + 4), s0 = *(const f32x4*)(mp + 1024), s1 = *(const f32x4*)(mp + 1028);
@@ -336,7 +338,7 @@
 template <int MODE>
 DI void phase_ln(const Params& p, const float* g, const float* bb, const float* modsh  ) {
     const float* R = (const float*)(p.ws + WS_R); float* Y = p.out + O_Y; bf16_t* U = (bf16_t*)(p.ws + WS_U);
-    const int lane = threadIdx.x & 63, w = threadIdx.x >> 6;
+    const int tidl = otid(); const int lane = tidl & 63, w = tidl >> 6;
     for (int row = blockIdx.x * 8 + w; row < TT; row += gridDim.x * 8) {
         f32x4 x[4]; float s = 0.f;
 #pragma unroll
@@ -361,7 +363,7 @@
 DI void phase_pool(const Params& p) {
     const float* Y = p.out + O_Y; const float* mod = (const float*)(p.ws + WS_MOD) + (size_t)NBC * 6144;
     bf16_t* U = (bf16_t*)(p.ws + WS_U);
-    const int tid = threadIdx.x, c = tid * 2, gi = c >> 8, w = 2 << gi;
+    const int tid = otid(), c = tid * 2, gi = c >> 8, w = 2 << gi;
     for (int it = blockIdx.x; it < 256; it += gridDim.x) {
         const int b = it >> 5, t0 = (it & 31) * 64, rb = b * SEQ;
         const f32x2 sh = *(const f32x2*)(mod + (size_t)b * 6144 + c), sc = *(const f32x2*)(mod + (size_t)b * 6144 + 1024 + c);
@@ -388,12 +390,14 @@
     }
 }
 
+DI bf16x8 packB(const f32x4& lo, const f32x4& hi) { u32x4 w = {pk2(lo[0], lo[1]), pk2(lo[2], lo[3]), pk2(hi[0], hi[1]), pk2(hi[2], hi[3])}; return __builtin_bit_cast(bf16x8, w); }
+DI bf16x8 lds2x4(const LAS bf16_t* p0) { const u32x2 a = *(const LAS u32x2*)p0, b = *(const LAS u32x2*)(p0 + 16); u32x4 w = {a.x, a.y, b.x, b.y}; return __builtin_bit_cast(bf16x8, w); }
 DI void prep_item(const Params& p, int item, LAS unsigned char* lds) {
-    const int tid = threadIdx.x, lane = tid & 63, w = tid >> 6;
+    const int tid = otid(), lane = tid & 63, w = tid >> 6;
     const int b = item >> 8, hk = (item >> 5) & 7, n = item & 31, t0 = n * 64, R0 = b * SEQ + t0;
     const bf16_t* proj = (const bf16_t*)(p.ws + WS_PROJ); const float* ba = (const float*)(p.ws + WS_BA);
     LAS bf16_t* QL = (LAS bf16_t*)lds; LAS bf16_t* KL = (LAS bf16_t*)(lds + 17408); LAS bf16_t* KTL = (LAS bf16_t*)(lds + 34816); LAS bf16_t* VTL = (LAS bf16_t*)(lds + 53248);
-    LAS float* NL = (LAS float*)(lds + 90112); LAS float* GCL = (LAS float*)(lds + 122880); LAS float* BL = (LAS float*)(lds + 123392); LAS float* SCL = (LAS float*)(lds + 123904);
+    LAS bf16_t* NB = (LAS bf16_t*)(lds + 90112); LAS bf16_t* TB = (LAS bf16_t*)(lds + 108544); LAS float* GCL = (LAS float*)(lds + 114688); LAS float* BL = (LAS float*)(lds + 115200); LAS float* SCL = (LAS float*)(lds + 115712);
     {
         const int tg = w, cgi = lane;
         const int cls = cgi < 16 ? 0 : (cgi < 32 ? 1 : 2);
@@ -441,7 +445,7 @@
             for (int cc = 0; cc < 8; ++cc) { float tcol[8];
 #pragma unroll
                 for (int tt = 0; tt < 8; ++tt) tcol[tt] = y[tt][cc];
-                const u32x4 v = pack8(tcol); *(LAS u32x4*)(TL + cc * 72 + 8 * tg) = v;
+                const u32x4 v = pack8(tcol); *(LAS u32x4*)(TL + cc * 72 + ((tg ^ (cgi & 7)) * 8)) = v;
                 if (cls == 1) *(u32x4*)(KTg + (size_t)cc * 64) = v; }
         }
         if (w < 2) { const int e = w, h = 2 * hk + e, row = R0 + lane;
@@ -457,6 +461,7 @@
         const int fr = lane & 15, fq = lane >> 4;
         for (int q = w; q < 32; q += 8) {
             const int type = q >> 4, jt = (q >> 2) & 3, it = q & 3;
+            if (it < jt && type == 0) continue;
             f32x4 c = {0.f, 0.f, 0.f, 0.f};
             if (it >= jt) { const LAS bf16_t* XL = type ? QL : KL;
 #pragma unroll
@@ -467,107 +472,189 @@
             for (int e = 0; e < 2; ++e) { const float gi = GCL[e * 64 + i], bi = BL[e * 64 + i]; f32x4 o;
 #pragma unroll
                 for (int r = 0; r < 4; ++r) { const int j = j0 + r; const float dec = __expf(gi - GCL[e * 64 + j]);
-                    o[r] = type ? (i >= j ? c[r] * dec : 0.f) : (i > j ? bi * c[r] * dec : 0.f); }
-                if (type == 0) *(LAS f32x4*)(NL + (e * 64 + i) * 64 + j0) = o;
-                else { bf16_t* at = (bf16_t*)(p.ws + WS_U) + ((size_t)((b * 16 + 2 * hk + e) * 32 + n) * 64 + i) * 64 + j0; u32x2 wv; wv.x = pk2(o[0], o[1]); wv.y = pk2(o[2], o[3]); *(u32x2*)at = wv; } }
+                    o[r] = type ? (i >= j ? c[r] * dec : 0.f) : (i > j ? -bi * c[r] * dec : 0.f); }
+                u32x2 wv; wv.x = pk2(o[0], o[1]); wv.y = pk2(o[2], o[3]);
+                if (type == 0) *(LAS u32x2*)(NB + (e * 64 + i) * 72 + j0) = wv;
+                else *(u32x2*)((bf16_t*)(p.ws + WS_U) + ((size_t)((b * 16 + 2 * hk + e) * 32 + n) * 64 + i) * 64 + j0) = wv; }
         }
     }
     __syncthreads();
     {
-        const int e = w >> 2, part = w & 3, h = 2 * hk + e;
-        const LAS bf16_t* src = part < 2 ? VTL + (e * 128 + part * 64 + lane) * 72 : KTL + ((part - 2) * 64 + lane) * 72;
-        const LAS float* sc = SCL + (e * 2 + (part >> 1)) * 64; const LAS float* Ne = NL + e * 4096;
-        float X[64];
-#pragma unroll
-        for (int k = 0; k < 8; ++k) { const u32x4 v = *(const LAS u32x4*)(src + 8 * k); float f[8]; unpack8(v, f); const f32x4 s0 = *(const LAS f32x4*)(sc + 8 * k), s1 = *(const LAS f32x4*)(sc + 8 * k + 4);
-#pragma unroll
-            for (int j = 0; j < 4; ++j) { X[8 * k + j] = f[j] * s0[j]; X[8 * k + 4 + j] = f[4 + j] * s1[j]; } }
-#pragma unroll
-        for (int i = 1; i < 64; ++i) { float a0 = 0.f, a1 = 0.f;
-#pragma unroll
-            for (int j4 = 0; j4 < (i + 3) / 4; ++j4) { const f32x4 nv = *(const LAS f32x4*)(Ne + i * 64 + 4 * j4);
-#pragma unroll
-                for (int r = 0; r < 4; ++r) if (4 * j4 + r < i) { if (r & 1) a1 += nv[r] * X[4 * j4 + r]; else a0 += nv[r] * X[4 * j4 + r]; } }
-            X[i] -= a0 + a1; }
-        if (part < 2) { bf16_t* vt = (bf16_t*)(p.ws + WS_VALT) + ((size_t)((b * 16 + h) * 32 + n) * 128 + part * 64 + lane) * 64;
-#pragma unroll
-            for (int k = 0; k < 8; ++k) *(u32x4*)(vt + 8 * k) = pack8(X + 8 * k); }
-        else { bf16_t* kc = (bf16_t*)(p.ws + WS_KCUM) + ((size_t)(b * 16 + h) * SEQ + t0) * 128 + (part - 2) * 64 + lane;
-#pragma unroll
-            for (int i = 0; i < 64; ++i) kc[(size_t)i * 128] = (bf16_t)(pk2(X[i], 0.f) & 0xffffu); }
+        const int e = w >> 2, blk = w & 3, c = lane & 15;
+        const LAS bf16_t* nb = NB + (e * 64 + 16 * blk) * 72 + 16 * blk;
+        float T[16]; T[0] = c == 0 ? 1.f : 0.f;
+#pragma unroll
+        for (int i = 1; i < 16; ++i) { float f[16]; unpack8(*(const LAS u32x4*)(nb + i * 72), f); unpack8(*(const LAS u32x4*)(nb + i * 72 + 8), f + 8);
+            float a = c == i ? 1.f : 0.f;
+#pragma unroll
+            for (int j = 0; j < i; ++j) a += f[j] * T[j];
+            T[i] = a; }
+        if (lane < 16) { LAS bf16_t* tb = TB + ((e * 4 + blk) * 16) * 24 + c;
+#pragma unroll
+            for (int i = 0; i < 16; ++i) tb[i * 24] = (bf16_t)(pk2(T[i], 0.f) & 0xffffu); }
+    }
+    __syncthreads();
+    {
+        const int fr = lane & 15, fq = lane >> 4;
+        const int e = w >> 2, part = (w >> 1) & 1, h = 2 * hk + e;
+        const LAS float* sc = SCL + (e * 2 + part) * 64;
+        const u32x2 z2 = {0u, 0u};
+        bf16x8 At[4];
+#pragma unroll
+        for (int ib = 0; ib < 4; ++ib) { const u32x2 t = *(const LAS u32x2*)(TB + ((e * 4 + ib) * 16 + fr) * 24 + 4 * fq); const u32x4 wv = {t.x, t.y, 0u, 0u}; At[ib] = __builtin_bit_cast(bf16x8, wv); }
+        const LAS bf16_t* nbe = NB + (e * 64 + fr) * 72 + 4 * fq;
+        const u32x2 n10 = *(const LAS u32x2*)(nbe + 16 * 72), n20 = *(const LAS u32x2*)(nbe + 32 * 72), n21 = *(const LAS u32x2*)(nbe + 32 * 72 + 16);
+        const u32x2 n30 = *(const LAS u32x2*)(nbe + 48 * 72), n31 = *(const LAS u32x2*)(nbe + 48 * 72 + 16), n32 = *(const LAS u32x2*)(nbe + 48 * 72 + 32);
+        const bf16x8 An1 = __builtin_bit_cast(bf16x8, ((u32x4){n10.x, n10.y, 0u, 0u})), An2 = __builtin_bit_cast(bf16x8, ((u32x4){n20.x, n20.y, n21.x, n21.y}));
+        const bf16x8 An3a = __builtin_bit_cast(bf16x8, ((u32x4){n30.x, n30.y, n31.x, n31.y})), An3b = __builtin_bit_cast(bf16x8, ((u32x4){n32.x, n32.y, 0u, 0u}));
+        const f32x4 zero4 = {0.f, 0.f, 0.f, 0.f};
+#pragma unroll
+        for (int u = 0; u < 4; ++u) {
+            const int col = 16 * ((w & 1) * 4 + u) + fr, rw = part ? col : e * 128 + col, sw = (rw >> 3) & 7;
+            const LAS bf16_t* src = (part ? KTL : VTL) + rw * 72 + 4 * (fq & 1);
+            f32x4 Y[4];
+#pragma unroll
+            for (int ib = 0; ib < 4; ++ib) { const u32x2 rv = *(const LAS u32x2*)(src + (((2 * ib + (fq >> 1)) ^ sw) * 8)); const f32x4 sv = *(const LAS f32x4*)(sc + 16 * ib + 4 * fq);
+                Y[ib] = (f32x4){bflo(rv.x) * sv[0], bfhi(rv.x) * sv[1], bflo(rv.y) * sv[2], bfhi(rv.y) * sv[3]}; }
+            const f32x4 X0 = MFMA16(At[0], packB(Y[0], zero4), zero4);
+            const f32x4 Y1 = MFMA16(An1, packB(X0, zero4), Y[1]);
+            const f32x4 X1 = MFMA16(At[1], packB(Y1, zero4), zero4);
+            const bf16x8 X01 = packB(X0, X1);
+            const f32x4 Y2 = MFMA16(An2, X01, Y[2]);
+            const f32x4 X2 = MFMA16(At[2], packB(Y2, zero4), zero4);
+            f32x4 Y3 = MFMA16(An3a, X01, Y[3]); Y3 = MFMA16(An3b, packB(X2, zero4), Y3);
+            const f32x4 X3 = MFMA16(At[3], packB(Y3, zero4), zero4);
+            const f32x4 X[4] = {X0, X1, X2, X3};
+            if (part == 0) { bf16_t* vt = (bf16_t*)(p.ws + WS_VALT) + ((size_t)((b * 16 + h) * 32 + n) * 128 + col) * 64 + 4 * fq;
+#pragma unroll
+                for (int ib = 0; ib < 4; ++ib) { u32x2 wv; wv.x = pk2(X[ib][0], X[ib][1]); wv.y = pk2(X[ib][2], X[ib][3]); *(u32x2*)(vt + 16 * ib) = wv; } }
+            else { bf16_t* kc = (bf16_t*)(p.ws + WS_KCUM) + ((size_t)(b * 16 + h) * SEQ + t0 + 4 * fq) * 128 + col;
+#pragma unroll
+                for (int ib = 0; ib < 4; ++ib)
+#pragma unroll
+                    for (int r = 0; r < 4; ++r) kc[(size_t)(16 * ib + r) * 128] = (bf16_t)(pk2(X[ib][r], 0.f) & 0xffffu); }
+        }
+        (void)z2;
     }
     __syncthreads();
 }
 DI void phase_prep(const Params& p, LAS unsigned char* lds) {
     for (int it = blockIdx.x; it < 2048; it += gridDim.x) prep_item(p, it, lds);
     const bf16_t* proj = (const bf16_t*)(p.ws + WS_PROJ);
-    for (int i = blockIdx.x * NTHR + threadIdx.x; i < 8 * 3 * 512; i += gridDim.x * NTHR) { const int c = (i & 511) * 8, bj = i >> 9, b = bj / 3, j = bj % 3;
+    const int tidc = otid();
+    for (int i = blockIdx.x * NTHR + tidc; i < 8 * 3 * 512; i += gridDim.x * NTHR) { const int c = (i & 511) * 8, bj = i >> 9, b = bj / 3, j = bj % 3;
         const u32x4 v = *(const u32x4*)(proj + (size_t)(b * SEQ + SEQ - 3 + j) * NPROJ + c); float f[8]; unpack8(v, f);
         float* o = p.out + O_PCONV + (size_t)bj * CONVD + c; *(f32x4*)o = (f32x4){f[0], f[1], f[2], f[3]}; *(f32x4*)(o + 4) = (f32x4){f[4], f[5], f[6], f[7]}; }
 }
 
-DI bf16x8 ld2x4(const bf16_t* p0) { const u32x2 a = *(const u32x2*)p0, b = *(const u32x2*)(p0 + 16); u32x4 w = {a.x, a.y, b.x, b.y}; return __builtin_bit_cast(bf16x8, w); }
-DI bf16x8 packB(const f32x4& lo, const f32x4& hi) { u32x4 w = {pk2(lo[0], lo[1]), pk2(lo[2], lo[3]), pk2(hi[0], hi[1]), pk2(hi[2], hi[3])}; return __builtin_bit_cast(bf16x8, w); }
-DI void scan_bh(const Params& p, int bh) {
-    const int tid = threadIdx.x, lane = tid & 63, w = tid >> 6, fr = lane & 15, fq = lane >> 4;
+DI void scan_bh(const Params& p, int bh, LAS unsigned char* lds) {
+    const int tid = otid(), lane = tid & 63, w = __builtin_amdgcn_readfirstlane(tid >> 6), fr = lane & 15, fq = lane >> 4;
     const int b = bh >> 4, h = bh & 15, hk = h >> 1;
     bf16_t* OG = (bf16_t*)(p.out);
-    float* SSQ = (float*)(p.ws + WS_SSQ);
-    if (w < 4) {
+    const bf16_t* KCg = (const bf16_t*)(p.ws + WS_KCUM) + (size_t)bh * SEQ * 128;
+    const bf16_t* QQg = (const bf16_t*)(p.ws + WS_Q) + (size_t)(b * 8 + hk) * SEQ * 128;
+    const bf16_t* ATg = (const bf16_t*)(p.ws + WS_U) + (size_t)bh * 32 * 4096;
+    const bf16_t* KTg = (const bf16_t*)(p.ws + WS_KT) + (size_t)(b * 8 + hk) * 32 * 8192;
+    const bf16_t* VTg = (const bf16_t*)(p.ws + WS_VALT) + (size_t)bh * 32 * 8192;
+    const float* gcg = (const float*)(p.ws + WS_GC) + (size_t)bh * SEQ;
+    constexpr int BUF = 62720, GC_OFF = 62464, OL_OFF = 125440, SL_OFF = 160256;
+    if (w >= 4) {
+        const int lt = tid - 256, r16 = lt >> 4, c16 = (lt & 15) * 8, r8 = lt >> 3, c8 = (lt & 7) * 8;
+        const bf16_t* proj = (const bf16_t*)(p.ws + WS_PROJ) + (size_t)b * SEQ * NPROJ + 4096 + h * 128 + c16;
+        const f32x4 nw0 = *(const f32x4*)(p.norm_w + c16), nw1 = *(const f32x4*)(p.norm_w + c16 + 4);
+        u32x4 rg[14]; f32x4 rgg = {0.f, 0.f, 0.f, 0.f};
+#define SC_LOADS(n) do { if (lt < 16) rgg = *(const f32x4*)(gcg + (n) * 64 + 4 * lt); \
+        _Pragma("unroll") for (int i = 0; i < 4; ++i) { rg[i] = *(const u32x4*)(KCg + (size_t)((n) * 64 + r16 + 16 * i) * 128 + c16); rg[4 + i] = *(const u32x4*)(QQg + (size_t)((n) * 64 + r16 + 16 * i) * 128 + c16); } \
+        _Pragma("unroll") for (int i = 0; i < 2; ++i) rg[8 + i] = *(const u32x4*)(ATg + (size_t)(n) * 4096 + (r8 + 32 * i) * 64 + c8); \
+        _Pragma("unroll") for (int i = 0; i < 4; ++i) rg[10 + i] = *(const u32x4*)(KTg + (size_t)(n) * 8192 + (r8 + 32 * i) * 64 + c8); } while (0)
+#define SC_STORES(bi) do { LAS unsigned char* bb_ = lds + (bi) * BUF; if (lt < 16) *(LAS f32x4*)(bb_ + GC_OFF + 16 * lt) = rgg; \
+        _Pragma("unroll") for (int i = 0; i < 4; ++i) { *(LAS u32x4*)(bb_ + ((r16 + 16 * i) * 136 + c16) * 2) = rg[i]; *(LAS u32x4*)(bb_ + 17408 + ((r16 + 16 * i) * 136 + c16) * 2) = rg[4 + i]; } \
+        _Pragma("unroll") for (int i = 0; i < 2; ++i) *(LAS u32x4*)(bb_ + 34816 + ((r8 + 32 * i) * 72 + c8) * 2) = rg[8 + i]; \
+        _Pragma("unroll") for (int i = 0; i < 4; ++i) *(LAS u32x4*)(bb_ + 44032 + ((r8 + 32 * i) * 72 + c8) * 2) = rg[10 + i]; } while (0)
+        SC_LOADS(0); SC_STORES(0);
+        __syncthreads();
+        for (int it = 0; it <= 32; ++it) {
+            u32x4 zr[4];
+            if (it >= 1) {
+#pragma unroll
+                for (int i = 0; i < 4; ++i) zr[i] = *(const u32x4*)(proj + (size_t)((it - 1) * 64 + r16 + 16 * i) * NPROJ); }
+            if (it + 1 < 32) SC_LOADS(it + 1);
+            if (it >= 1) { const int ob = (it - 1) & 1; const LAS bf16_t* OL = (const LAS bf16_t*)(lds + OL_OFF + ob * 17408); const LAS float* SL = (const LAS float*)(lds + SL_OFF + ob * 1024);
+#pragma unroll
+                for (int i = 0; i < 4; ++i) { const int row = r16 + 16 * i; float o[8], z[8]; unpack8(*(const LAS u32x4*)(OL + row * 136 + c16), o); unpack8(zr[i], z);
+                    const f32x4 sp = *(const LAS f32x4*)(SL + row * 4); const float rs = rsqrtf(((sp[0] + sp[1]) + (sp[2] + sp[3])) * (1.f / 128.f) + 1e-6f);
+#pragma unroll
+                    for (int j = 0; j < 8; ++j) o[j] = o[j] * rs * (j < 4 ? nw0[j] : nw1[j - 4]) * silu_f(z[j]);
+                    *(u32x4*)(OG + ((size_t)b * SEQ + (it - 1) * 64 + row) * 2048 + h * 128 + c16) = pack8(o); } }
+            if (it + 1 < 32) SC_STORES((it + 1) & 1);
+            __syncthreads();
+        }
+#undef SC_LOADS
+#undef SC_STORES
+    } else {
         const int dv0 = 32 * w;
         f32x4 S[8][2];
 #pragma unroll
         for (int kb = 0; kb < 8; ++kb) { S[kb][0] = (f32x4){0.f, 0.f, 0.f, 0.f}; S[kb][1] = (f32x4){0.f, 0.f, 0.f, 0.f}; }
-        for (int n = 0; n < 32; ++n) {
-            const bf16_t* KC = (const bf16_t*)(p.ws + WS_KCUM) + ((size_t)bh * SEQ + n * 64) * 128;
-            const bf16_t* QQ = (const bf16_t*)(p.ws + WS_Q) + ((size_t)(b * 8 + hk) * SEQ + n * 64) * 128;
-            const bf16_t* AT = (const bf16_t*)(p.ws + WS_U) + (size_t)(bh * 32 + n) * 4096;
-            const bf16_t* KTp = (const bf16_t*)(p.ws + WS_KT) + (size_t)((b * 8 + hk) * 32 + n) * 8192;
-            const bf16_t* VT = (const bf16_t*)(p.ws + WS_VALT) + (size_t)(bh * 32 + n) * 8192;
-            const float* gcp = (const float*)(p.ws + WS_GC) + (size_t)bh * SEQ + n * 64;
-            const float gl = gcp[63], egl = __expf(gl);
-            bf16x8 Sb[4][2];
-#pragma unroll
-            for (int ks = 0; ks < 4; ++ks) { Sb[ks][0] = packB(S[2 * ks][0], S[2 * ks + 1][0]); Sb[ks][1] = packB(S[2 * ks][1], S[2 * ks + 1][1]); }
-            u32x2 vb[4][2], vs[4][2];
-#pragma unroll
-            for (int mt = 0; mt < 4; ++mt) {
-                f32x4 pa = {0.f, 0.f, 0.f, 0.f}, pb = pa, qa = pa, qb = pa;
-#pragma unroll
-                for (int ks = 0; ks < 4; ++ks) { const bf16x8 ak = ld2x4(KC + (size_t)(16 * mt + fr) * 128 + 32 * ks + 4 * fq), aq = ld2x4(QQ + (size_t)(16 * mt + fr) * 128 + 32 * ks + 4 * fq);
-                    pa = MFMA16(ak, Sb[ks][0], pa); pb = MFMA16(ak, Sb[ks][1], pb); qa = MFMA16(aq, Sb[ks][0], qa); qb = MFMA16(aq, Sb[ks][1], qb); }
-                const u32x2 v0 = *(const u32x2*)(VT + (size_t)(dv0 + fr) * 64 + 16 * mt + 4 * fq), v1 = *(const u32x2*)(VT + (size_t)(dv0 + 16 + fr) * 64 + 16 * mt + 4 * fq);
-                const f32x4 vn0 = (f32x4){bflo(v0.x), bfhi(v0.x), bflo(v0.y), bfhi(v0.y)} - pa, vn1 = (f32x4){bflo(v1.x), bfhi(v1.x), bflo(v1.y), bfhi(v1.y)} - pb;
-                const f32x4 gcr = *(const f32x4*)(gcp + 16 * mt + 4 * fq);
-                f32x4 eg, dd;
-#pragma unroll
-                for (int r = 0; r < 4; ++r) { eg[r] = __expf(gcr[r]); dd[r] = __expf(gl - gcr[r]); }
-                vb[mt][0] = (u32x2){pk2(vn0[0], vn0[1]), pk2(vn0[2], vn0[3])}; vb[mt][1] = (u32x2){pk2(vn1[0], vn1[1]), pk2(vn1[2], vn1[3])};
-                { const f32x4 s0 = vn0 * dd, s1 = vn1 * dd; vs[mt][0] = (u32x2){pk2(s0[0], s0[1]), pk2(s0[2], s0[3])}; vs[mt][1] = (u32x2){pk2(s1[0], s1[1]), pk2(s1[2], s1[3])}; }
-                f32x4 o0 = qa * eg, o1 = qb * eg;
-#pragma unroll
-                for (int kk = 0; kk < 2; ++kk) if (2 * kk <= mt) { const bf16x8 aa = ld2x4(AT + (size_t)(16 * mt + fr) * 64 + 32 * kk + 4 * fq);
-                    const u32x2 z2 = {0u, 0u}; const u32x2 h0 = (2 * kk + 1 <= mt) ? vb[2 * kk + 1][0] : z2, h1 = (2 * kk + 1 <= mt) ? vb[2 * kk + 1][1] : z2;
-                    const u32x4 w0 = {vb[2 * kk][0].x, vb[2 * kk][0].y, h0.x, h0.y}, w1 = {vb[2 * kk][1].x, vb[2 * kk][1].y, h1.x, h1.y};
-                    o0 = MFMA16(aa, __builtin_bit_cast(bf16x8, w0), o0); o1 = MFMA16(aa, __builtin_bit_cast(bf16x8, w1), o1); }
-                f32x4 sq = o0 * o0 + o1 * o1;
-#pragma unroll
-                for (int r = 0; r < 4; ++r) { float sx = sq[r]; sx += __shfl_xor(sx, 1); sx += __shfl_xor(sx, 2); sx += __shfl_xor(sx, 4); sx += __shfl_xor(sx, 8); sq[r] = sx; }
-#pragma unroll
-                for (int r = 0; r < 4; ++r) { const size_t row = (size_t)b * SEQ + n * 64 + 16 * mt + 4 * fq + r; bf16_t* op = OG + row * 2048 + h * 128 + dv0 + fr;
-                    op[0] = (bf16_t)(pk2(o0[r], 0.f) & 0xffffu); op[16] = (bf16_t)(pk2(o1[r], 0.f) & 0xffffu);
-                    if (fr == 0) SSQ[(row * 16 + h) * 4 + w] = sq[r]; }
+        u32x2 vtc[4][2], vtn[4][2];
+#pragma unroll
+        for (int mt = 0; mt < 4; ++mt) { vtc[mt][0] = *(const u32x2*)(VTg + (size_t)(dv0 + fr) * 64 + 16 * mt + 4 * fq); vtc[mt][1] = *(const u32x2*)(VTg + (size_t)(dv0 + 16 + fr) * 64 + 16 * mt + 4 * fq); }
+        __syncthreads();
+        for (int it = 0; it <= 32; ++it) {
+            if (it < 32) {
+                const int nn = it + 1 < 32 ? it + 1 : it;
+#pragma unroll
+                for (int mt = 0; mt < 4; ++mt) { vtn[mt][0] = *(const u32x2*)(VTg + (size_t)nn * 8192 + (size_t)(dv0 + fr) * 64 + 16 * mt + 4 * fq); vtn[mt][1] = *(const u32x2*)(VTg + (size_t)nn * 8192 + (size_t)(dv0 + 16 + fr) * 64 + 16 * mt + 4 * fq); }
+                const LAS bf16_t* KCl = (const LAS bf16_t*)(lds + (it & 1) * BUF); const LAS bf16_t* QQl = KCl + 8704; const LAS bf16_t* ATl = KCl + 17408; const LAS bf16_t* KTl = KCl + 22016;
+                LAS bf16_t* OL = (LAS bf16_t*)(lds + OL_OFF + (it & 1) * 17408); LAS float* SL = (LAS float*)(lds + SL_OFF + (it & 1) * 1024);
+                const LAS float* GCl = (const LAS float*)(lds + (it & 1) * BUF + GC_OFF);
+                const float gl = GCl[63], egl = __expf(gl);
+                bf16x8 Sb[4][2];
+#pragma unroll
+                for (int ks = 0; ks < 4; ++ks) { Sb[ks][0] = packB(S[2 * ks][0], S[2 * ks + 1][0]); Sb[ks][1] = packB(S[2 * ks][1], S[2 * ks + 1][1]); }
+                u32x2 vb[4][2], vs[4][2];
+#pragma unroll
+                for (int mt = 0; mt < 4; ++mt) {
+                    f32x4 pa = {0.f, 0.f, 0.f, 0.f}, pb = pa, qa = pa, qb = pa;
+#pragma unroll
+                    for (int ks = 0; ks < 4; ++ks) { const bf16x8 ak = lds2x4(KCl + (16 * mt + fr) * 136 + 32 * ks + 4 * fq), aq = lds2x4(QQl + (16 * mt + fr) * 136 + 32 * ks + 4 * fq);
+                        pa = MFMA16(ak, Sb[ks][0], pa); pb = MFMA16(ak, Sb[ks][1], pb); qa = MFMA16(aq, Sb[ks][0], qa); qb = MFMA16(aq, Sb[ks][1], qb); }
+                    const u32x2 v0 = vtc[mt][0], v1 = vtc[mt][1];
+                    const f32x4 vn0 = (f32x4){bflo(v0.x), bfhi(v0.x), bflo(v0.y), bfhi(v0.y)} - pa, vn1 = (f32x4){bflo(v1.x), bfhi(v1.x), bflo(v1.y), bfhi(v1.y)} - pb;
+                    const f32x4 gcr = *(const LAS f32x4*)(GCl + 16 * mt + 4 * fq);
+                    f32x4 eg, dd;
+#pragma unroll
+                    for (int r = 0; r < 4; ++r) { eg[r] = __expf(gcr[r]); dd[r] = __expf(gl - gcr[r]); }
+                    vb[mt][0] = (u32x2){pk2(vn0[0], vn0[1]), pk2(vn0[2], vn0[3])}; vb[mt][1] = (u32x2){pk2(vn1[0], vn1[1]), pk2(vn1[2], vn1[3])};
+                    { const f32x4 s0 = vn0 * dd, s1 = vn1 * dd; vs[mt][0] = (u32x2){pk2(s0[0], s0[1]), pk2(s0[2], s0[3])}; vs[mt][1] = (u32x2){pk2(s1[0], s1[1]), pk2(s1[2], s1[3])}; }
+                    f32x4 o0 = qa * eg, o1 = qb * eg;
+#pragma unroll
+                    for (int kk = 0; kk < 2; ++kk) if (2 * kk <= mt) { const bf16x8 aa = lds2x4(ATl + (16 * mt + fr) * 72 + 32 * kk + 4 * fq);
+                        const u32x2 z2 = {0u, 0u}; const u32x2 h0 = (2 * kk + 1 <= mt) ? vb[2 * kk + 1][0] : z2, h1 = (2 * kk + 1 <= mt) ? vb[2 * kk + 1][1] : z2;
+                        const u32x4 w0 = {vb[2 * kk][0].x, vb[2 * kk][0].y, h0.x, h0.y}, w1 = {vb[2 * kk][1].x, vb[2 * kk][1].y, h1.x, h1.y};
+                        o0 = MFMA16(aa, __builtin_bit_cast(bf16x8, w0), o0); o1 = MFMA16(aa, __builtin_bit_cast(bf16x8, w1), o1); }
+                    f32x4 sq = o0 * o0 + o1 * o1;
+#pragma unroll
+                    for (int r = 0; r < 4; ++r) { float sx = sq[r]; sx += __shfl_xor(sx, 1); sx += __shfl_xor(sx, 2); sx += __shfl_xor(sx, 4); sx += __shfl_xor(sx, 8); sq[r] = sx; }
+#pragma unroll
+                    for (int r = 0; r < 4; ++r) { const int row = 16 * mt + 4 * fq + r; LAS bf16_t* op = OL + row * 136 + dv0 + fr;
+                        op[0] = (bf16_t)(pk2(o0[r], 0.f) & 0xffffu); op[16] = (bf16_t)(pk2(o1[r], 0.f) & 0xffffu);
+                        if (fr == 0) SL[row * 4 + w] = sq[r]; }
+                }
+                bf16x8 Vs[2][2];
+#pragma unroll
+                for (int kk = 0; kk < 2; ++kk)
+#pragma unroll
+                    for (int ct = 0; ct < 2; ++ct) { const u32x4 wv = {vs[2 * kk][ct].x, vs[2 * kk][ct].y, vs[2 * kk + 1][ct].x, vs[2 * kk + 1][ct].y}; Vs[kk][ct] = __builtin_bit_cast(bf16x8, wv); }
+#pragma unroll
+                for (int kb = 0; kb < 8; ++kb) { S[kb][0] *= egl; S[kb][1] *= egl;
+#pragma unroll
+                    for (int kk = 0; kk < 2; ++kk) { const bf16x8 aa = lds2x4(KTl + (16 * kb + fr) * 72 + 32 * kk + 4 * fq);
+                        S[kb][0] = MFMA16(aa, Vs[kk][0], S[kb][0]); S[kb][1] = MFMA16(aa, Vs[kk][1], S[kb][1]); } }
+#pragma unroll
+                for (int mt = 0; mt < 4; ++mt) { vtc[mt][0] = vtn[mt][0]; vtc[mt][1] = vtn[mt][1]; }
             }
-            bf16x8 Vs[2][2];
-#pragma unroll
-            for (int kk = 0; kk < 2; ++kk)
-#pragma unroll
-                for (int ct = 0; ct < 2; ++ct) { const u32x4 wv = {vs[2 * kk][ct].x, vs[2 * kk][ct].y, vs[2 * kk + 1][ct].x, vs[2 * kk + 1][ct].y}; Vs[kk][ct] = __builtin_bit_cast(bf16x8, wv); }
-#pragma unroll
-            for (int kb = 0; kb < 8; ++kb) { S[kb][0] *= egl; S[kb][1] *= egl;
-#pragma unroll
-                for (int kk = 0; kk < 2; ++kk) { const bf16x8 aa = ld2x4(KTp + (size_t)(16 * kb + fr) * 64 + 32 * kk + 4 * fq);
-                    S[kb][0] = MFMA16(aa, Vs[kk][0], S[kb][0]); S[kb][1] = MFMA16(aa, Vs[kk][1], S[kb][1]); } }
+            __syncthreads();
         }
         float* ps = p.out + O_PS + (size_t)bh * 16384;
 #pragma unroll
@@ -575,16 +662,6 @@
 #pragma unroll
             for (int r = 0; r < 4; ++r) { ps[(size_t)(16 * kb + 4 * fq + r) * 128 + dv0 + fr] = S[kb][0][r]; ps[(size_t)(16 * kb + 4 * fq + r) * 128 + dv0 + 16 + fr] = S[kb][1][r]; }
     }
-    __threadfence();
-    __syncthreads();
-    const bf16_t* proj = (const bf16_t*)(p.ws + WS_PROJ);
-    for (int idx = tid; idx < SEQ * 16; idx += NTHR) { const int t = idx >> 4, c8 = (idx & 15) * 8; const size_t row = (size_t)b * SEQ + t;
-        bf16_t* op = OG + row * 2048 + h * 128 + c8; float o[8], z[8]; unpack8(*(const u32x4*)op, o); unpack8(*(const u32x4*)(proj + row * NPROJ + 4096 + h * 128 + c8), z);
-        const f32x4 sp = *(const f32x4*)(SSQ + (row * 16 + h) * 4); const float rs = rsqrtf(((sp[0] + sp[1]) + (sp[2] + sp[3])) * (1.f / 128.f) + 1e-6f);
-        const f32x4 n0 = *(const f32x4*)(p.norm_w + c8), n1 = *(const f32x4*)(p.norm_w + c8 + 4);
-#pragma unroll
-        for (int j = 0; j < 8; ++j) o[j] = o[j] * rs * (j < 4 ? n0[j] : n1[j - 4]) * silu_f(z[j]);
-        *(u32x4*)op = pack8(o); }
 }
 DI void sample_item(const Params& p, int item, LAS float* sm, int gt  ) {
     const int sb = item >> 4, h = item & 15, hk = h >> 1, row = TP + sb;
@@ -592,6 +669,11 @@
     const float* cs = p.st_conv + (size_t)sb * 3 * CONVD;
     LAS float* qv = sm; LAS float* kv = sm + 128; LAS float* vv = sm + 256; LAS float* red = sm + 384;
     LAS float* part = sm + 400;
+    const int rg = gt >> 5, c4 = (gt & 31) * 4;
+    const float* S0 = p.st_S + ((size_t)(sb * 16 + h) * 128 + rg * 16) * 128 + c4;
+    f32x4 Sr[16];
+#pragma unroll
+    for (int r = 0; r < 16; ++r) Sr[r] = *(const f32x4*)(S0 + (size_t)r * 128);
     {
         const int c = gt < 128 ? hk * 128 + gt : 1024 + hk * 128 + (gt - 128);
         const float cur = bflo((unsigned)proj[c]); const float x0 = cs[c], x1 = cs[CONVD + c], x2 = cs[2 * CONVD + c];
@@ -614,11 +696,9 @@
     __syncthreads();
     const float qs = rsqrtf(red[0] + 1e-6f) * 0.08838834764831845f, ksc = rsqrtf(red[1] + 1e-6f), qk = red[2] * qs * ksc;
     const float beta = sigmoid_f(ba[h]), g = -__expf(p.A_log[h]) * softplus_f(ba[16 + h] + p.dt_bias[h]), eg = __expf(g);
-    const int rg = gt >> 5, c4 = (gt & 31) * 4;
-    const float* S0 = p.st_S + ((size_t)(sb * 16 + h) * 128 + rg * 16) * 128 + c4;
-    f32x4 Sr[16]; f32x4 ks4 = {0.f, 0.f, 0.f, 0.f}, qs4 = ks4;
-#pragma unroll
-    for (int r = 0; r < 16; ++r) { Sr[r] = *(const f32x4*)(S0 + (size_t)r * 128); const float kr = kv[rg * 16 + r], qr = qv[rg * 16 + r]; ks4 += Sr[r] * kr; qs4 += Sr[r] * qr; }
+    f32x4 ks4 = {0.f, 0.f, 0.f, 0.f}, qs4 = ks4;
+#pragma unroll
+    for (int r = 0; r < 16; ++r) { const float kr = kv[rg * 16 + r], qr = qv[rg * 16 + r]; ks4 += Sr[r] * kr; qs4 += Sr[r] * qr; }
     *(LAS f32x4*)(part + rg * 128 + c4) = ks4; *(LAS f32x4*)(part + 1024 + rg * 128 + c4) = qs4;
     __syncthreads();
     f32x4 kS = {0.f, 0.f, 0.f, 0.f}, qS = kS;
@@ -648,9 +728,9 @@
 DI void phase_scan(const Params& p, LAS unsigned char* lds) {
     const int G = gridDim.x, bx = blockIdx.x;
     const int half = G / 2 > 0 ? G / 2 : 1;
-    if (bx < half) { for (int bh = bx; bh < 128; bh += half) { scan_bh(p, bh); __syncthreads(); } }
+    if (bx < half) { for (int bh = bx; bh < 128; bh += half) { scan_bh(p, bh, lds); __syncthreads(); } }
     if (bx >= half || G == 1) {
-        const int nb = G == 1 ? 1 : G - half, me = G == 1 ? 0 : bx - half; const int grp = threadIdx.x >> 8, gt = threadIdx.x & 255;
+        const int nb = G == 1 ? 1 : G - half, me = G == 1 ? 0 : bx - half; const int tids = otid(); const int grp = tids >> 8, gt = tids & 255;
         LAS float* sm = (LAS float*)lds + grp * 4096;
         for (int it = me * 2 + grp; it < 2048; it += nb * 2) sample_item(p, it, sm, gt);
     }
```

After: 2.139 ms. 1.2x faster.
